# Kernel optimization log

Hardware: AMD Instinct MI355X
Metric: run time of the kernel (lower is better)

The kernel has to match this reference:

```python
"""Hybrid parallel-head-group backbone for a flow-matching / diffusion generator over latent tokens.

Two consecutive layers of one trunk. Every layer is a single sandwich-normalised, adaLN-modulated
mixer sub-layer whose mixing width (= D_MODEL) is split into three head groups that read the same
normalised input through ONE combined input projection and are merged by concatenation into ONE
output projection:
  A) differential attention (6 heads, two softmax maps per head, learned lambda, 2-D axial rotary)
  B) 2-D neighbourhood attention over the 64-wide latent grid (6 heads, clamped 8x16 window,
     learned relative-position bias), keys/values gathered per query grid row
  C) chunked gMLP spatial gating (4 channel groups, 128x128 position-mixing matrix per group,
     bidirectional)
Each branch also owns a SiLU gate path of its own width (Mamba-block style widening).
Context tokens form an un-noised prefix through the same weights, modulated by c_ctx, reading
only context; latent queries read their latent keys plus all context keys in one softmax.

Inputs:  x (BATCH, SEQ, D_MODEL), c (BATCH, D_MODEL), ctx (BATCH, CTX_LEN, D_MODEL), c_ctx (D_MODEL,),
         per-layer parameters stacked on a leading DEPTH axis.
Output:  latent stream (BATCH, SEQ, D_MODEL).
"""
import math
import jax
import jax.numpy as jnp
from jax import lax

D_MODEL = 2048
BATCH = 4
SEQ = 4096
DEPTH = 2

CTX_LEN = 256
GRID_W = 64
HEAD_DIM = 128
DA_WIDTH = 3 * D_MODEL // 8
NA_WIDTH = 3 * D_MODEL // 8
MLP_WIDTH = D_MODEL // 4
DA_HEADS = DA_WIDTH // HEAD_DIM
NA_HEADS = NA_WIDTH // HEAD_DIM
MLP_GROUPS = MLP_WIDTH // HEAD_DIM
DA_QK_DIM = HEAD_DIM // 2
NA_WIN_H = 8
NA_WIN_W = 16
CHUNK = 128
Q_BLOCK = 128
ROPE_BASE = 10000.0
EPS = 1e-6
IN_SIZES = (DA_WIDTH,) * 4 + (NA_WIDTH,) * 4 + (MLP_WIDTH,) * 3
IN_OFFSETS = tuple(sum(IN_SIZES[:i]) for i in range(len(IN_SIZES) + 1))
IN_WIDTH = IN_OFFSETS[-1]
MIX_WIDTH = DA_WIDTH + NA_WIDTH + MLP_WIDTH


def rms_norm(x, g):
    xf = x.astype(jnp.float32)
    y = xf * lax.rsqrt(jnp.mean(xf * xf, axis=-1, keepdims=True) + EPS)
    return (y * g.astype(jnp.float32)).astype(x.dtype)


def layer_norm(x, g, b):
    xf = x.astype(jnp.float32)
    mu = jnp.mean(xf, axis=-1, keepdims=True)
    xc = xf - mu
    y = xc * lax.rsqrt(jnp.mean(xc * xc, axis=-1, keepdims=True) + EPS)
    return (y * g.astype(jnp.float32) + b.astype(jnp.float32)).astype(x.dtype)


def _rotate(xp, ang):
    h = xp.shape[-1] // 2
    x1, x2 = xp[..., :h], xp[..., h:]
    cos, sin = jnp.cos(ang), jnp.sin(ang)
    return jnp.concatenate([x1 * cos - x2 * sin, x2 * cos + x1 * sin], axis=-1)


def rope_2d(x, row, col):
    n = x.shape[-1] // 4
    freqs = ROPE_BASE ** (-jnp.arange(n, dtype=jnp.float32) / n)
    ar = (row.astype(jnp.float32)[:, None] * freqs)[:, None, None, :]
    ac = (col.astype(jnp.float32)[:, None] * freqs)[:, None, None, :]
    xr = _rotate(x[..., :2 * n].astype(jnp.float32), ar)
    xc = _rotate(x[..., 2 * n:].astype(jnp.float32), ac)
    return jnp.concatenate([xr, xc], axis=-1).astype(x.dtype)


def diff_attn(q, k, v, lam):
    s = jnp.einsum('bqhid,bkhid->bhiqk', q, k).astype(jnp.float32) * (q.shape[-1] ** -0.5)
    p = jax.nn.softmax(s, axis=-1)
    a = p[:, :, 0] - lam * p[:, :, 1]
    return jnp.einsum('bhqk,bkhd->bqhd', a.astype(v.dtype), v)


def softmax_attn(q, k, v):
    s = jnp.einsum('bqhd,bkhd->bhqk', q, k).astype(jnp.float32) * (q.shape[-1] ** -0.5)
    p = jax.nn.softmax(s, axis=-1)
    return jnp.einsum('bhqk,bkhd->bqhd', p.astype(v.dtype), v)


def neighbourhood_attn(q, k, v, kc, vc, rpb):
    B, S, H, d = q.shape
    rows = S // GRID_W
    kh = min(NA_WIN_H, rows)
    kw = NA_WIN_W
    qg = q.reshape(B, rows, GRID_W, H, d)
    kg = k.reshape(B, rows, GRID_W, H, d)
    vg = v.reshape(B, rows, GRID_W, H, d)
    cols = jnp.arange(GRID_W)
    cs = jnp.clip(cols - kw // 2, 0, GRID_W - kw)
    colidx = cs[:, None] + jnp.arange(kw)[None, :]
    rel_col = colidx - cols[:, None] + (NA_WIN_W - 1)
    scale = d ** -0.5

    def one_row(r):
        rs = jnp.clip(r - kh // 2, 0, rows - kh)
        qr = lax.dynamic_index_in_dim(qg, r, axis=1, keepdims=False)
        kr = lax.dynamic_slice_in_dim(kg, rs, kh, axis=1)
        vr = lax.dynamic_slice_in_dim(vg, rs, kh, axis=1)
        kwin = kr[:, :, colidx]
        vwin = vr[:, :, colidx]
        rel_row = rs + jnp.arange(kh) - r + (NA_WIN_H - 1)
        bias = rpb[:, rel_row[None, :, None], rel_col[:, None, :]]
        s_loc = (jnp.einsum('bchd,bicjhd->bhcij', qr, kwin).astype(jnp.float32) * scale
                 + bias.astype(jnp.float32)[None])
        s_loc = s_loc.reshape(B, H, GRID_W, kh * kw)
        s_ctx = jnp.einsum('bchd,bnhd->bhcn', qr, kc).astype(jnp.float32) * scale
        p = jax.nn.softmax(jnp.concatenate([s_loc, s_ctx], axis=-1), axis=-1).astype(v.dtype)
        p_loc = p[..., :kh * kw].reshape(B, H, GRID_W, kh, kw)
        p_ctx = p[..., kh * kw:]
        return (jnp.einsum('bhcij,bicjhd->bchd', p_loc, vwin)
                + jnp.einsum('bhcn,bnhd->bchd', p_ctx, vc))

    out = lax.map(one_row, jnp.arange(rows))
    return out.transpose(1, 0, 2, 3, 4).reshape(B, S, H, d)


def spatial_gating(u, v, ln_g, ln_b, w_s, b_s):
    B, N, G, c = u.shape
    vn = layer_norm(v, ln_g, ln_b).reshape(B, N // CHUNK, CHUNK, G, c)
    mixed = jnp.einsum('gpq,bnqgc->bnpgc', w_s, vn) + b_s.T[None, None, :, :, None]
    return u * mixed.reshape(B, N, G, c)


def _split_cols(p):
    return [p[..., a:b] for a, b in zip(IN_OFFSETS[:-1], IN_OFFSETS[1:])]


def _branch_out(o, z, g, factor):
    return (rms_norm(o, g) * factor).reshape(z.shape) * jax.nn.silu(z)


def _mixer(h_a, h_n, h_m, z_a, z_n, z_m, w_out, da_g, na_g, mlp_g, lam_init):
    ya = _branch_out(h_a, z_a, da_g, 1.0 - lam_init)
    yn = _branch_out(h_n, z_n, na_g, 1.0)
    ym = _branch_out(h_m, z_m, mlp_g, 1.0)
    return jnp.concatenate([ya, yn, ym], axis=-1) @ w_out


def _layer(x, xc, c, c_ctx, ada_w, ada_b, pre_g, post_g, w_in, w_out,
           lam_q1, lam_k1, lam_q2, lam_k2, da_g, na_rpb, na_g,
           mlp_ln_g, mlp_ln_b, mlp_ws, mlp_bs, mlp_g, layer_idx, ctx_out):
    B, S, _ = x.shape
    C = xc.shape[1]
    lam_init = 0.8 - 0.6 * math.exp(-0.3 * layer_idx)
    lam = (jnp.exp(jnp.sum(lam_q1.astype(jnp.float32) * lam_k1.astype(jnp.float32)))
           - jnp.exp(jnp.sum(lam_q2.astype(jnp.float32) * lam_k2.astype(jnp.float32)))
           + lam_init)

    shift, scale, gate = jnp.split(jax.nn.silu(c) @ ada_w + ada_b, 3, axis=-1)
    shift_c, scale_c, gate_c = jnp.split(jax.nn.silu(c_ctx) @ ada_w + ada_b, 3, axis=-1)
    h = rms_norm(x, pre_g) * (1.0 + scale[:, None, :]) + shift[:, None, :]
    hc = rms_norm(xc, pre_g) * (1.0 + scale_c) + shift_c

    aq, ak, av, az, nq, nk, nv, nz, mu, mv, mz = _split_cols(h @ w_in)
    if ctx_out:
        caq, cak, cav, caz, cnq, cnk, cnv, cnz, cmu, cmv, cmz = _split_cols(hc @ w_in)
    else:
        cak, cav = jnp.split(hc @ w_in[:, IN_OFFSETS[1]:IN_OFFSETS[3]], 2, axis=-1)
        cnk, cnv = jnp.split(hc @ w_in[:, IN_OFFSETS[5]:IN_OFFSETS[7]], 2, axis=-1)

    pos = jnp.arange(S)
    row, col = pos // GRID_W, pos % GRID_W

    dq = rope_2d(aq.reshape(B, S, DA_HEADS, 2, DA_QK_DIM), row, col)
    dk = rope_2d(ak.reshape(B, S, DA_HEADS, 2, DA_QK_DIM), row, col)
    dv = av.reshape(B, S, DA_HEADS, HEAD_DIM)
    dkc = cak.reshape(B, C, DA_HEADS, 2, DA_QK_DIM)
    dvc = cav.reshape(B, C, DA_HEADS, HEAD_DIM)
    k_all = jnp.concatenate([dk, dkc], axis=1)
    v_all = jnp.concatenate([dv, dvc], axis=1)
    qb = dq.reshape(B, S // Q_BLOCK, Q_BLOCK, DA_HEADS, 2, DA_QK_DIM).swapaxes(0, 1)
    oa = lax.map(lambda qi: diff_attn(qi, k_all, v_all, lam), qb)
    oa = oa.swapaxes(0, 1).reshape(B, S, DA_HEADS, HEAD_DIM)

    nkc = cnk.reshape(B, C, NA_HEADS, HEAD_DIM)
    nvc = cnv.reshape(B, C, NA_HEADS, HEAD_DIM)
    on = neighbourhood_attn(nq.reshape(B, S, NA_HEADS, HEAD_DIM), nk.reshape(B, S, NA_HEADS, HEAD_DIM),
                            nv.reshape(B, S, NA_HEADS, HEAD_DIM), nkc, nvc, na_rpb)

    om = spatial_gating(jax.nn.gelu(mu).reshape(B, S, MLP_GROUPS, HEAD_DIM),
                        jax.nn.gelu(mv).reshape(B, S, MLP_GROUPS, HEAD_DIM),
                        mlp_ln_g, mlp_ln_b, mlp_ws, mlp_bs)

    y = _mixer(oa, on, om, az, nz, mz, w_out, da_g, na_g, mlp_g, lam_init)
    x = x + gate[:, None, :] * rms_norm(y, post_g)

    if ctx_out:
        oca = diff_attn(caq.reshape(B, C, DA_HEADS, 2, DA_QK_DIM), dkc, dvc, lam)
        ocn = softmax_attn(cnq.reshape(B, C, NA_HEADS, HEAD_DIM), nkc, nvc)
        ocm = spatial_gating(jax.nn.gelu(cmu).reshape(B, C, MLP_GROUPS, HEAD_DIM),
                             jax.nn.gelu(cmv).reshape(B, C, MLP_GROUPS, HEAD_DIM),
                             mlp_ln_g, mlp_ln_b, mlp_ws, mlp_bs)
        yc = _mixer(oca, ocn, ocm, caz, cnz, cmz, w_out, da_g, na_g, mlp_g, lam_init)
        xc = xc + gate_c * rms_norm(yc, post_g)
    return x, xc


def setup_inputs(seed: int = 0) -> dict:
    key = jax.random.key(seed)
    ks = jax.random.split(key, 24)
    n = jax.random.normal
    f = jnp.float32
    L, D = DEPTH, D_MODEL
    return {
        "x": n(ks[0], (BATCH, SEQ, D), f),
        "c": n(ks[1], (BATCH, D), f),
        "ctx": n(ks[2], (BATCH, CTX_LEN, D), f),
        "c_ctx": n(ks[3], (D,), f),
        "ada_w": n(ks[4], (L, D, 3 * D), f) * (0.5 * D ** -0.5),
        "ada_b": n(ks[5], (L, 3 * D), f) * 0.01,
        "pre_g": 1.0 + 0.05 * n(ks[6], (L, D), f),
        "post_g": 1.0 + 0.05 * n(ks[7], (L, D), f),
        "w_in": n(ks[8], (L, D, IN_WIDTH), f) * D ** -0.5,
        "w_out": n(ks[9], (L, MIX_WIDTH, D), f) * MIX_WIDTH ** -0.5,
        "lam_q1": 0.1 * n(ks[10], (L, DA_QK_DIM), f),
        "lam_k1": 0.1 * n(ks[11], (L, DA_QK_DIM), f),
        "lam_q2": 0.1 * n(ks[12], (L, DA_QK_DIM), f),
        "lam_k2": 0.1 * n(ks[13], (L, DA_QK_DIM), f),
        "da_g": 1.0 + 0.05 * n(ks[14], (L, HEAD_DIM), f),
        "na_rpb": 0.1 * n(ks[15], (L, NA_HEADS, 2 * NA_WIN_H - 1, 2 * NA_WIN_W - 1), f),
        "na_g": 1.0 + 0.05 * n(ks[16], (L, NA_HEADS, HEAD_DIM), f),
        "mlp_ln_g": 1.0 + 0.05 * n(ks[17], (L, MLP_GROUPS, HEAD_DIM), f),
        "mlp_ln_b": 0.02 * n(ks[18], (L, MLP_GROUPS, HEAD_DIM), f),
        "mlp_ws": n(ks[19], (L, MLP_GROUPS, CHUNK, CHUNK), f) * CHUNK ** -0.5,
        "mlp_bs": 1.0 + 0.05 * n(ks[20], (L, MLP_GROUPS, CHUNK), f),
        "mlp_g": 1.0 + 0.05 * n(ks[21], (L, MLP_GROUPS, HEAD_DIM), f),
    }


def reference(x, c, ctx, c_ctx, ada_w, ada_b, pre_g, post_g, w_in, w_out,
              lam_q1, lam_k1, lam_q2, lam_k2, da_g, na_rpb, na_g,
              mlp_ln_g, mlp_ln_b, mlp_ws, mlp_bs, mlp_g):
    xc = ctx
    for l in range(DEPTH):
        x, xc = _layer(x, xc, c, c_ctx, ada_w[l], ada_b[l], pre_g[l], post_g[l], w_in[l], w_out[l],
                       lam_q1[l], lam_k1[l], lam_q2[l], lam_k2[l], da_g[l], na_rpb[l], na_g[l],
                       mlp_ln_g[l], mlp_ln_b[l], mlp_ws[l], mlp_bs[l], mlp_g[l],
                       l, l < DEPTH - 1)
    return x
```

## Files before the change

kernel.hip:

```cpp
#include <hip/hip_runtime.h>
#include <hip/hip_cooperative_groups.h>
#include <cstdio>
#include <cstdint>
namespace cg = cooperative_groups;
#ifndef UNIT_MASK
#define UNIT_MASK 31
#endif

#ifndef MK_SINGLE
#define MK_SINGLE 1
#endif

#define LAS __attribute__((address_space(3)))
typedef unsigned short bf16_t;
typedef short bf16x8 __attribute__((ext_vector_type(8)));
typedef short s16x4 __attribute__((ext_vector_type(4)));
typedef float f32x2 __attribute__((ext_vector_type(2)));
typedef float f32x4 __attribute__((ext_vector_type(4)));
typedef float f32x8 __attribute__((ext_vector_type(8)));
typedef float f32x16 __attribute__((ext_vector_type(16)));
typedef unsigned u32x2 __attribute__((ext_vector_type(2)));
typedef unsigned u32x4 __attribute__((ext_vector_type(4)));

constexpr int DM = 2048, NB = 4, SEQ = 4096, CTXL = 256, NLAT = NB * SEQ, NCTX = NB * CTXL, MROWS = NLAT + NCTX;
constexpr int INW = 7680, LDP = INW, HD = 128;
constexpr int C_AQ = 0, C_AK = 768, C_AV = 1536, C_AZ = 2304, C_NQ = 3072, C_NK = 3840, C_NV = 4608, C_NZ = 5376, C_MU = 6144, C_MV = 6656, C_MZ = 7168;
constexpr float EPS = 1e-6f;
constexpr float LOG2E = 1.4426950408889634f;

constexpr size_t MiB = 1u << 20;
constexpr size_t WS_CTL = 0, CTL_BYTES = 1 * MiB;
constexpr size_t CTL_QCTR = 256;
constexpr size_t CTL_MOD = 4096;
constexpr size_t CTL_ROWSS = 262144;
constexpr size_t CTL_BAR = 524288;
constexpr size_t WS_TAB = 1 * MiB;
constexpr size_t WS_WSB = 1 * MiB + 65536;
constexpr size_t WS_WIN = 2 * MiB;
constexpr size_t WS_WOUT = 62 * MiB;
constexpr size_t WS_H = 78 * MiB;
constexpr size_t WS_XC1 = 146 * MiB;
constexpr size_t WS_P = 154 * MiB;
constexpr size_t WS_END = 409 * MiB;

constexpr int LDS_BYTES = 147456;
constexpr int MISC_OFF = 139264;

struct Params {
    const float *x, *c, *ctx, *c_ctx, *ada_w, *ada_b, *pre_g, *post_g, *w_in, *w_out, *lq1, *lk1, *lq2, *lk2, *da_g, *rpb, *na_g, *ln_g, *ln_b, *mws, *mbs, *mlp_g;
    float* out; unsigned char* ws; int ph_lo, ph_hi;
};

__device__ __forceinline__ unsigned cvt_pk_bf16(float lo, float hi) { unsigned r; asm volatile("v_cvt_pk_bf16_f32 %0, %1, %2" : "=v"(r) : "v"(lo), "v"(hi)); return r; }
__device__ __forceinline__ float bf_lo(unsigned w) { return __uint_as_float(w << 16); }
__device__ __forceinline__ float bf_hi(unsigned w) { return __uint_as_float(w & 0xffff0000u); }
__device__ __forceinline__ float wave_sum(float v) {
#pragma unroll
    for (int o = 1; o < 64; o <<= 1) v += __shfl_xor(v, o);
    return v;
}
__device__ __forceinline__ float silu_f(float z) { return z * __builtin_amdgcn_rcpf(1.0f + __builtin_amdgcn_exp2f(-z * LOG2E)); }
__device__ __forceinline__ float gelu_tanh(float x) {
    const float u = 0.7978845608028654f * (x + 0.044715f * x * x * x);
    return x * __builtin_amdgcn_rcpf(1.0f + __builtin_amdgcn_exp2f(-2.0f * LOG2E * u));
}

namespace pg8 {
constexpr int BM = 256, BK = 64, HALF = 128, HTB = HALF * BK * 2, STAGE_BYTES = 8 * HTB, NXCD = 8, WGM = 8;
__host__ __device__ __forceinline__ int lds_byte(int r, int c) { const int st = (r >> 4) * 2 + (c >> 5), rr = r & 15, cc = c & 31, ob = rr * 64 + cc * 2; return st * 1024 + (ob ^ (((ob >> 9) & 1) << 5)); }
__host__ __device__ __forceinline__ void stage_rc(int b, int& R, int& C) { const int st = b / 1024, sb = b % 1024, swz = sb ^ (((sb >> 9) & 1) << 5); R = (st >> 1) * 16 + swz / 64; C = (st & 1) * 32 + (swz % 64) / 2; }
__host__ __device__ __forceinline__ int perm32(int rho) { const int n = rho >> 4, i = rho & 15; return 8 * (i >> 2) + 4 * n + (i & 3); }

struct Unit { int pm, pn; };
struct Gemm { const bf16_t* A; const bf16_t* Bt; int K; };

struct Sched {
    int nM, nN, nwg, G, c, extra;
    __device__ void init(int nM_, int nN_, int G_, int c_, int extra_) { nM = nM_; nN = nN_; nwg = nM * nN; G = G_; c = c_; extra = extra_; }
    __device__ bool next(int i, Unit& u) const {
        const long L = (long)i * G + c;
        if (L < nwg) {
            int wgid = (int)L; { const int q = nwg / NXCD, r = nwg % NXCD, xcd = wgid % NXCD, off = wgid / NXCD; wgid = (xcd < r ? xcd * (q + 1) : r * (q + 1) + (xcd - r) * q) + off; }
            const int nig = WGM * nN, gid = wgid / nig, fm = gid * WGM, gsz = (nM - fm) < WGM ? (nM - fm) : WGM;
            u.pm = fm + ((wgid % nig) % gsz); u.pn = (wgid % nig) / gsz; return true;
        }
        const int e = (int)(L - nwg); if (e >= extra) return false;
        const int t = e >> 2; u.pm = 64 + (e & 3); u.pn = t < 6 ? 3 + t : 9 + t; return true;
    }
};

template <class Epi>
__device__ __forceinline__ void gemm_phase(LAS unsigned char* lds, const Gemm g, const Sched& S, const Epi& E) {
    const int tid = threadIdx.x, wid = __builtin_amdgcn_readfirstlane(tid >> 6), lane = tid & 63, wr = wid >> 2, wc = wid & 3, fr = lane & 15, fq = lane >> 4;
    const int K = g.K, nt = K / BK;
    unsigned voffA[2], voffB[2];
#pragma unroll
    for (int i = 0; i < 2; ++i) { int R, C; stage_rc(tid * 16 + i * 8192, R, C); const int Rb = Epi::PERM ? ((R & ~31) + perm32(R & 31)) : R;
        voffA[i] = (unsigned)(R * K + C) * 2u; voffB[i] = (unsigned)(Rb * K + C) * 2u; }
    const size_t kstep = (size_t)(BK * 2);
    const size_t hstep = (size_t)HALF * K * 2;
    const size_t tstep = 2 * hstep;
    const unsigned ldsw = (unsigned)wid * 1024u;
    const int aoff = lds_byte(wr * 64 + fr, fq * 8), boff = lds_byte(wc * 32 + fr, fq * 8);
#define PG8_SA(b, h) (((b) * 2 + (h)) * HTB)
#define PG8_SB(b, h) ((4 + (b) * 2 + (h)) * HTB)
#define PG8_STAGE(bufoff, gbase, voff) do { _Pragma("unroll") for (int _i = 0; _i < 2; ++_i) \
        __builtin_amdgcn_global_load_lds((const unsigned*)((const char*)(gbase) + (voff)[_i]), (LAS unsigned*)(lds + (bufoff) + ldsw + _i * 8192), 16, 0, 0); } while (0)
#define PG8_LDA(dst, b, h) do { _Pragma("unroll") for (int m = 0; m < 4; ++m) _Pragma("unroll") for (int k = 0; k < 2; ++k) dst[m][k] = *(const LAS bf16x8*)(lds + PG8_SA(b, h) + aoff + m * 2048 + k * 1024); } while (0)
#define PG8_LDB(dst, b, h) do { _Pragma("unroll") for (int n = 0; n < 2; ++n) _Pragma("unroll") for (int k = 0; k < 2; ++k) dst[n][k] = *(const LAS bf16x8*)(lds + PG8_SB(b, h) + boff + n * 2048 + k * 1024); } while (0)
#define PG8_MMA(ai, bj, At, Bt) do { __builtin_amdgcn_s_setprio(1); _Pragma("unroll") for (int m = 0; m < 4; ++m) _Pragma("unroll") for (int n = 0; n < 2; ++n) _Pragma("unroll") for (int k = 0; k < 2; ++k) \
        acc[ai][bj][m][n] = __builtin_amdgcn_mfma_f32_16x16x32_bf16(Bt[n][k], At[m][k], acc[ai][bj][m][n], 0, 0, 0); __builtin_amdgcn_s_setprio(0); } while (0)
#define PG8_WAIT_V(n) asm volatile("s_waitcnt vmcnt(" #n ")" ::: "memory")
#define PG8_WAIT_L(n) asm volatile("s_waitcnt lgkmcnt(" #n ")" ::: "memory")
#define PG8_BAR __builtin_amdgcn_s_barrier()
#define PG8_SCHED __builtin_amdgcn_sched_barrier(0)
    Unit cur, nxt; int ui = 0;
    if (!S.next(0, cur)) return;
    f32x4 acc[2][2][4][2];
#pragma unroll
    for (int a = 0; a < 2; ++a)
#pragma unroll
        for (int b = 0; b < 2; ++b)
#pragma unroll
            for (int m = 0; m < 4; ++m)
#pragma unroll
                for (int n = 0; n < 2; ++n) acc[a][b][m][n] = (f32x4){0.f, 0.f, 0.f, 0.f};
    bf16x8 At[4][2], B0[2][2], B1[2][2];
    const char* cA = (const char*)g.A + (size_t)cur.pm * tstep; const char* cB = (const char*)g.Bt + (size_t)cur.pn * tstep;
    PG8_STAGE(PG8_SB(0, 0), cB, voffB); PG8_STAGE(PG8_SB(0, 1), cB + hstep, voffB); PG8_STAGE(PG8_SA(0, 0), cA, voffA); PG8_STAGE(PG8_SA(0, 1), cA + hstep, voffA);
    if (wr == 1) PG8_BAR;
    PG8_WAIT_V(2); PG8_BAR;
    PG8_STAGE(PG8_SB(1, 0), cB + kstep, voffB); PG8_STAGE(PG8_SA(1, 0), cA + kstep, voffA); PG8_STAGE(PG8_SB(1, 1), cB + hstep + kstep, voffB);
    PG8_WAIT_V(6); PG8_BAR;
    for (;;) {
        const bool has_next = S.next(ui + 1, nxt);
        const char* nA = has_next ? (const char*)g.A + (size_t)nxt.pm * tstep : cA; const char* nB = has_next ? (const char*)g.Bt + (size_t)nxt.pn * tstep : cB;
        for (int t = 0; t < nt; t += 2) {
            const bool last = (t == nt - 2);
            const char* a1 = cA + (size_t)(t + 1) * kstep;
            const char* a2 = last ? nA : cA + (size_t)(t + 2) * kstep; const char* b2 = last ? nB : cB + (size_t)(t + 2) * kstep;
            const char* a3 = a2 + kstep; const char* b3 = b2 + kstep;
            PG8_LDB(B0, 0, 0); PG8_LDB(B1, 0, 1); PG8_SCHED; PG8_LDA(At, 0, 0); PG8_STAGE(PG8_SA(1, 1), a1 + hstep, voffA);
            PG8_WAIT_V(8); PG8_WAIT_L(0); PG8_BAR; PG8_MMA(0, 0, At, B0); PG8_MMA(0, 1, At, B1); PG8_BAR; PG8_SCHED;
            PG8_LDA(At, 0, 1); PG8_STAGE(PG8_SB(0, 0), b2, voffB); PG8_STAGE(PG8_SB(0, 1), b2 + hstep, voffB); PG8_STAGE(PG8_SA(0, 0), a2, voffA);
            PG8_WAIT_V(8); PG8_WAIT_L(0); PG8_BAR; PG8_MMA(1, 0, At, B0); PG8_MMA(1, 1, At, B1); PG8_BAR; PG8_SCHED;
            PG8_LDB(B0, 1, 0); PG8_LDB(B1, 1, 1); PG8_SCHED; PG8_LDA(At, 1, 0); PG8_STAGE(PG8_SA(0, 1), a2 + hstep, voffA);
            PG8_WAIT_V(8); PG8_WAIT_L(0); PG8_BAR; PG8_MMA(0, 0, At, B0); PG8_MMA(0, 1, At, B1); PG8_BAR; PG8_SCHED;
            PG8_LDA(At, 1, 1); PG8_STAGE(PG8_SB(1, 0), b3, voffB); PG8_STAGE(PG8_SB(1, 1), b3 + hstep, voffB); PG8_STAGE(PG8_SA(1, 0), a3, voffA);
            PG8_WAIT_V(8); PG8_WAIT_L(0); PG8_BAR; PG8_MMA(1, 0, At, B0); PG8_MMA(1, 1, At, B1); PG8_BAR; PG8_SCHED;
        }
        if (wr == 0) PG8_BAR;
        E(acc, cur, wr, wc, fr, fq);
        if (!has_next) break;
#pragma unroll
        for (int a = 0; a < 2; ++a)
#pragma unroll
            for (int b = 0; b < 2; ++b)
#pragma unroll
                for (int m = 0; m < 4; ++m)
#pragma unroll
                    for (int n = 0; n < 2; ++n) acc[a][b][m][n] = (f32x4){0.f, 0.f, 0.f, 0.f};
        cur = nxt; cA = nA; cB = nB; ++ui;
        if (wr == 1) PG8_BAR;
    }
    PG8_WAIT_V(0);
    PG8_BAR;
#undef PG8_SA
#undef PG8_SB
#undef PG8_STAGE
#undef PG8_LDA
#undef PG8_LDB
#undef PG8_MMA
#undef PG8_WAIT_V
#undef PG8_WAIT_L
#undef PG8_BAR
#undef PG8_SCHED
}

struct Epi1 {
    static constexpr bool PERM = true;
    bf16_t* O; const float* cs; const float* sn;
    __device__ __forceinline__ void operator()(const f32x4 (&acc)[2][2][4][2], const Unit& u, int wr, int wc, int fr, int fq) const {
        const int row0 = u.pm * BM + wr * 64 + fr, col0 = u.pn * BM + wc * 32 + 8 * fq;
        const bool rope = (u.pn < 6) && (u.pm < 64), gelu = (u.pn >= 24) && (u.pn < 28);
        const float sgn = (fq < 2) ? -1.f : 1.f;
#pragma unroll
        for (int ai = 0; ai < 2; ++ai)
#pragma unroll
            for (int m = 0; m < 4; ++m) {
                const int row = row0 + ai * HALF + m * 16;
                bf16_t* rowp = O + (size_t)row * LDP + col0;
                f32x4 c0 = {1.f, 1.f, 1.f, 1.f}, c1 = c0, s0 = {0.f, 0.f, 0.f, 0.f}, s1 = s0;
                if (rope) { const int s = row & (SEQ - 1); const int pos = (wc & 1) ? (s & 63) : (s >> 6); const int ti = pos * 16 + 8 * (fq & 1);
                    c0 = *(const f32x4*)(cs + ti); c1 = *(const f32x4*)(cs + ti + 4); s0 = *(const f32x4*)(sn + ti); s1 = *(const f32x4*)(sn + ti + 4);
                    s0 = s0 * sgn; s1 = s1 * sgn; }
#pragma unroll
                for (int bj = 0; bj < 2; ++bj) { f32x4 v0 = acc[ai][bj][m][0], v1 = acc[ai][bj][m][1];
                    if (rope) { f32x4 q0, q1;
#pragma unroll
                        for (int e = 0; e < 4; ++e) { q0[e] = __shfl_xor(v0[e], 32); q1[e] = __shfl_xor(v1[e], 32); }
                        v0 = v0 * c0 + q0 * s0; v1 = v1 * c1 + q1 * s1; }
                    if (gelu) {
#pragma unroll
                        for (int e = 0; e < 4; ++e) { v0[e] = gelu_tanh(v0[e]); v1[e] = gelu_tanh(v1[e]); } }
                    u32x4 w; w.x = cvt_pk_bf16(v0[0], v0[1]); w.y = cvt_pk_bf16(v0[2], v0[3]); w.z = cvt_pk_bf16(v1[0], v1[1]); w.w = cvt_pk_bf16(v1[2], v1[3]);
                    *(u32x4*)(rowp + bj * HALF) = w; } }
    }
};
struct Epi2 {
    static constexpr bool PERM = false;
    float* Yf; float* rowss;
    __device__ __forceinline__ void operator()(const f32x4 (&acc)[2][2][4][2], const Unit& u, int wr, int wc, int fr, int fq) const {
        const int row0 = u.pm * BM + wr * 64 + fr, col0 = u.pn * BM + wc * 32 + 4 * fq;
#pragma unroll
        for (int ai = 0; ai < 2; ++ai)
#pragma unroll
            for (int m = 0; m < 4; ++m) { const int row = row0 + ai * HALF + m * 16; float* rowp = Yf + (size_t)row * DM + col0; float ss = 0.f;
#pragma unroll
                for (int bj = 0; bj < 2; ++bj)
#pragma unroll
                    for (int n = 0; n < 2; ++n) { const f32x4 v = acc[ai][bj][m][n]; *(f32x4*)(rowp + bj * HALF + n * 16) = v; ss += (v[0] * v[0] + v[1] * v[1]) + (v[2] * v[2] + v[3] * v[3]); }
                ss += __shfl_xor(ss, 16); ss += __shfl_xor(ss, 32);
                if (fq == 0) atomicAdd(rowss + row, ss); }
    }
};
}

namespace att {
constexpr int SHM_V = 64 * 128 * 2, SHM_K = 64 * 128 * 2;
constexpr int WSF_OFF = 2 * SHM_V + 2 * SHM_K;
constexpr int BIAS_OFF = WSF_OFF + 2048;
constexpr int XS = 132;
constexpr float THR = 8.f;
#define KSWZ(row, colB) ((row) * 256 + ((colB) ^ (((row) & 7) << 4)))
#define SBAR() __builtin_amdgcn_sched_barrier(0)
__device__ __forceinline__ int crow(int r, int hi) { return (r & 3) + 8 * (r >> 2) + 4 * hi; }
__device__ __forceinline__ bf16x8 ld8(const bf16_t* p) { return *reinterpret_cast<const bf16x8*>(p); }

template <int MODE> struct ModeC { static constexpr float SC = (MODE == 0) ? 0.125f : 0.08838834764831845f; };

template <int MODE>
__device__ __forceinline__ void partialSM(f32x16& p0, f32x16& p1, float& m_reg, float& mn, float& alpha) {
    constexpr float C = ModeC<MODE>::SC * LOG2E;
    float pmax = p0[0];
#pragma unroll
    for (int r = 1; r < 16; ++r) pmax = fmaxf(pmax, p0[r]);
#pragma unroll
    for (int r = 0; r < 16; ++r) pmax = fmaxf(pmax, p1[r]);
    { auto rr = __builtin_amdgcn_permlane32_swap(__float_as_uint(pmax), __float_as_uint(pmax), false, false);
      pmax = fmaxf(__uint_as_float(rr[0]), __uint_as_float(rr[1])); }
    if (__builtin_expect(__all(pmax - m_reg <= THR / ModeC<MODE>::SC), 1)) { mn = m_reg; alpha = 1.f; }
    else { mn = fmaxf(m_reg, pmax); alpha = __builtin_amdgcn_exp2f((m_reg - mn) * C); m_reg = mn; }
    const float mnC = -mn * C;
#pragma unroll
    for (int r = 0; r < 16; ++r) p0[r] = fmaf(p0[r], C, mnC);
#pragma unroll
    for (int r = 0; r < 16; ++r) p1[r] = fmaf(p1[r], C, mnC);
#pragma unroll
    for (int r = 0; r < 16; ++r) p0[r] = __builtin_amdgcn_exp2f(p0[r]);
}
__device__ __forceinline__ void finishSM(f32x16& p0, f32x16& p1, float alpha, float& l_reg, bf16x8& pa0, bf16x8& pa1, bf16x8& pa2, bf16x8& pa3) {
#pragma unroll
    for (int r = 0; r < 16; ++r) p1[r] = __builtin_amdgcn_exp2f(p1[r]);
    float ps = 0;
#pragma unroll
    for (int r = 0; r < 16; ++r) ps += p0[r];
#pragma unroll
    for (int r = 0; r < 16; ++r) ps += p1[r];
    { auto rr = __builtin_amdgcn_permlane32_swap(__float_as_uint(ps), __float_as_uint(ps), false, false);
      ps = __uint_as_float(rr[0]) + __uint_as_float(rr[1]); }
    l_reg = l_reg * alpha + ps;
#define PK4(P, BASE, OUT) do { unsigned a0 = cvt_pk_bf16(P[BASE + 0], P[BASE + 1]), a1 = cvt_pk_bf16(P[BASE + 2], P[BASE + 3]);   \
    unsigned b0 = cvt_pk_bf16(P[BASE + 4], P[BASE + 5]), b1 = cvt_pk_bf16(P[BASE + 6], P[BASE + 7]);                              \
    auto r0 = __builtin_amdgcn_permlane32_swap(a0, b0, false, false); auto r1 = __builtin_amdgcn_permlane32_swap(a1, b1, false, false); \
    u32x4 w = {r0[0], r1[0], r0[1], r1[1]}; OUT = *reinterpret_cast<bf16x8*>(&w); } while (0)
    PK4(p0, 0, pa0); PK4(p0, 8, pa1); PK4(p1, 0, pa2); PK4(p1, 8, pa3);
#undef PK4
}
template <int ND0>
__device__ __forceinline__ void qkt(f32x16& p0, f32x16& p1, const LAS char* Ks, const bf16x8* qr, int r32, int hi, int dbase) {
    p0 = f32x16{}; p1 = f32x16{};
#pragma unroll
    for (int d0 = 0; d0 < ND0; ++d0) { const int cb = ((dbase + d0) * 16 + hi * 8) * 2;
        const bf16x8 b0 = *reinterpret_cast<const LAS bf16x8*>(Ks + KSWZ(r32, cb));
        const bf16x8 b1 = *reinterpret_cast<const LAS bf16x8*>(Ks + KSWZ(32 + r32, cb));
        p0 = __builtin_amdgcn_mfma_f32_32x32x16_bf16(b0, qr[d0], p0, 0, 0, 0);
        p1 = __builtin_amdgcn_mfma_f32_32x32x16_bf16(b1, qr[d0], p1, 0, 0, 0); }
}
__device__ __forceinline__ int v_st(int k, int c) { const int kk = (k & ~0xC) | ((k & 4) << 1) | ((k & 8) >> 1); return ((kk >> 3) * 4 + (c >> 5)) * 512 + ((kk & 7) * 32 + (c & 31)) * 2; }
__device__ __forceinline__ int v_rd_base(int lane) { return ((lane & 3) << 3) | (((lane >> 2) & 3) << 6) | (((lane >> 4) & 1) << 5) | (((lane >> 5) & 1) << 8); }
constexpr int v_rd_off(int d0, int ks, int half) { return d0 * 512 + ks * 4096 + half * 2048; }
template <int OFF> __device__ __forceinline__ s16x4 tr_read(int vb) {
    s16x4 r; asm volatile("ds_read_b64_tr_b16 %0, %1 offset:%2" : "=&v"(r) : "v"(vb), "i"(OFF) : "memory"); return r;
}
template <int D0> __device__ __forceinline__ void pv_one(f32x16& od, int vb, bf16x8 pa0, bf16x8 pa1, bf16x8 pa2, bf16x8 pa3) {
    const s16x4 l0 = tr_read<v_rd_off(D0, 0, 0)>(vb), h0 = tr_read<v_rd_off(D0, 0, 1)>(vb), l1 = tr_read<v_rd_off(D0, 1, 0)>(vb), h1 = tr_read<v_rd_off(D0, 1, 1)>(vb);
    const s16x4 l2 = tr_read<v_rd_off(D0, 2, 0)>(vb), h2 = tr_read<v_rd_off(D0, 2, 1)>(vb), l3 = tr_read<v_rd_off(D0, 3, 0)>(vb), h3 = tr_read<v_rd_off(D0, 3, 1)>(vb);
    asm volatile("s_waitcnt lgkmcnt(0)" ::: "memory"); SBAR();
#define PKV(L, H) (bf16x8){L[0], L[1], L[2], L[3], H[0], H[1], H[2], H[3]}
    od = __builtin_amdgcn_mfma_f32_32x32x16_bf16(pa0, PKV(l0, h0), od, 0, 0, 0);
    od = __builtin_amdgcn_mfma_f32_32x32x16_bf16(pa1, PKV(l1, h1), od, 0, 0, 0);
    od = __builtin_amdgcn_mfma_f32_32x32x16_bf16(pa2, PKV(l2, h2), od, 0, 0, 0);
    od = __builtin_amdgcn_mfma_f32_32x32x16_bf16(pa3, PKV(l3, h3), od, 0, 0, 0);
#undef PKV
}
__device__ __forceinline__ void pv_d0(f32x16* o, int vb, bf16x8 pa0, bf16x8 pa1, bf16x8 pa2, bf16x8 pa3) {
    pv_one<0>(o[0], vb, pa0, pa1, pa2, pa3); pv_one<1>(o[1], vb, pa0, pa1, pa2, pa3); pv_one<2>(o[2], vb, pa0, pa1, pa2, pa3); pv_one<3>(o[3], vb, pa0, pa1, pa2, pa3);
}

template <bool MLP>
__device__ __forceinline__ void final_pass(const LAS float* X, int nrows, const bf16_t* Z, bf16_t* Y, const float* g, float factor, const bf16_t* U, const float* rowb) {
    for (int idx = threadIdx.x; idx < nrows * 4; idx += 512) {
        const int row = idx >> 2, seg = idx & 3;
        f32x4 x[8];
#pragma unroll
        for (int i = 0; i < 8; ++i) x[i] = *reinterpret_cast<const LAS f32x4*>(X + row * XS + seg * 32 + 4 * i);
        if (MLP) { const float rb = rowb[row]; const u32x4* up = reinterpret_cast<const u32x4*>(U + (size_t)row * LDP + seg * 32);
#pragma unroll
            for (int i = 0; i < 4; ++i) { const u32x4 w = up[i];
                x[2 * i][0] = (x[2 * i][0] + rb) * bf_lo(w.x); x[2 * i][1] = (x[2 * i][1] + rb) * bf_hi(w.x); x[2 * i][2] = (x[2 * i][2] + rb) * bf_lo(w.y); x[2 * i][3] = (x[2 * i][3] + rb) * bf_hi(w.y);
                x[2 * i + 1][0] = (x[2 * i + 1][0] + rb) * bf_lo(w.z); x[2 * i + 1][1] = (x[2 * i + 1][1] + rb) * bf_hi(w.z); x[2 * i + 1][2] = (x[2 * i + 1][2] + rb) * bf_lo(w.w); x[2 * i + 1][3] = (x[2 * i + 1][3] + rb) * bf_hi(w.w); } }
        float ss = 0.f;
#pragma unroll
        for (int i = 0; i < 8; ++i) ss += (x[i][0] * x[i][0] + x[i][1] * x[i][1]) + (x[i][2] * x[i][2] + x[i][3] * x[i][3]);
        ss += __shfl_xor(ss, 1); ss += __shfl_xor(ss, 2);
        const float rstd = __builtin_amdgcn_rsqf(ss * (1.0f / 128.0f) + EPS) * factor;
        const u32x4* zp = reinterpret_cast<const u32x4*>(Z + (size_t)row * LDP + seg * 32);
        const f32x4* gp = reinterpret_cast<const f32x4*>(g + seg * 32);
        u32x4* yp = reinterpret_cast<u32x4*>(Y + (size_t)row * DM + seg * 32);
#pragma unroll
        for (int i = 0; i < 4; ++i) { const u32x4 w = zp[i]; const f32x4 g0 = gp[2 * i], g1 = gp[2 * i + 1]; const f32x4 a = x[2 * i], b = x[2 * i + 1];
            u32x4 o;
            o.x = cvt_pk_bf16(a[0] * rstd * g0[0] * silu_f(bf_lo(w.x)), a[1] * rstd * g0[1] * silu_f(bf_hi(w.x)));
            o.y = cvt_pk_bf16(a[2] * rstd * g0[2] * silu_f(bf_lo(w.y)), a[3] * rstd * g0[3] * silu_f(bf_hi(w.y)));
            o.z = cvt_pk_bf16(b[0] * rstd * g1[0] * silu_f(bf_lo(w.z)), b[1] * rstd * g1[1] * silu_f(bf_hi(w.z)));
            o.w = cvt_pk_bf16(b[2] * rstd * g1[2] * silu_f(bf_lo(w.w)), b[3] * rstd * g1[3] * silu_f(bf_hi(w.w)));
            yp[i] = o; }
    }
}

struct AttnArgs {
    const bf16_t* Q;
    const bf16_t *K1, *K2, *V1, *V2;
    int n1, n2, NT;
    int R0, kfirst;
    const float* rpb;
    const bf16_t* Z; bf16_t* Y; const float* g; float factor, lam;
};
template <int MODE>
__device__ __forceinline__ void attn_epilogue(LAS char* lds, const AttnArgs& a, f32x16 (&o)[4], float l_reg, LAS float* li_l, int map, int qg, int r32, int hi) {
    if (hi == 0) li_l[r32] = l_reg; asm volatile("s_waitcnt lgkmcnt(0)" ::: "memory");
    float rli[16];
#pragma unroll
    for (int r = 0; r < 16; ++r) rli[r] = __builtin_amdgcn_rcpf(li_l[crow(r, hi)]);
    __syncthreads();
    LAS float* X = (LAS float*)lds;
    if (MODE != 0 || map == 0) {
#pragma unroll
        for (int r = 0; r < 16; ++r)
#pragma unroll
            for (int d0 = 0; d0 < 4; ++d0) X[(qg * 32 + crow(r, hi)) * XS + d0 * 32 + r32] = o[d0][r] * rli[r];
    }
    __syncthreads();
    if (MODE == 0) {
        if (map == 1) {
#pragma unroll
            for (int r = 0; r < 16; ++r)
#pragma unroll
                for (int d0 = 0; d0 < 4; ++d0) { LAS float* xp = X + (qg * 32 + crow(r, hi)) * XS + d0 * 32 + r32; *xp = *xp - a.lam * (o[d0][r] * rli[r]); }
        }
        __syncthreads();
    }
    final_pass<false>(X, (MODE == 0) ? 128 : 256, a.Z, a.Y, a.g, a.factor, nullptr, nullptr);
    __syncthreads();
}
template <int MODE>
__device__ __forceinline__ void attn_unit(LAS char* lds, const AttnArgs& a) {
    constexpr int ND0 = (MODE == 0) ? 4 : 8;
    constexpr float SC = ModeC<MODE>::SC;
    int tid_ = threadIdx.x; asm volatile("" : "+v"(tid_));
    const int tid = tid_, wid = __builtin_amdgcn_readfirstlane(tid >> 6), lane = tid & 63, r32 = lane & 31, hi = lane >> 5;
    const int map = (MODE == 0) ? (wid >> 2) : 0, qg = (MODE == 0) ? (wid & 3) : wid;
    LAS char* V_lds = lds; LAS char* K_lds = lds + 2 * SHM_V;
    LAS float* wsf = (LAS float*)(lds + WSF_OFF) + wid * 64; LAS float* li_l = wsf; LAS float* al_l = wsf + 32;
    LAS float* bias_l = (LAS float*)(lds + BIAS_OFF);
    float m_reg = -1e30f, l_reg = 0; f32x16 o[4] = {}; bf16x8 qr[ND0];
    const bf16_t* Qw = a.Q + (size_t)(qg * 32 + r32) * LDP + map * 64 + hi * 8;
#pragma unroll
    for (int d0 = 0; d0 < ND0; ++d0) qr[d0] = ld8(Qw + d0 * 16);
    const int nr = a.R0 + (wid >> 1), nqc = 32 * (wid & 1) + r32;
    const int ncs = min(max(nqc - 8, 0), 48), nrs = min(max(nr - 4, 0), 56);
    if (MODE == 1) { if (tid < 465) bias_l[tid] = a.rpb[tid] * (1.0f / SC); }
    const int sr = tid >> 4, sc = (tid & 15) * 8, vst0 = v_st(sr, sc), vst1 = v_st(32 + sr, sc);
    const int vb0 = (int)(uintptr_t)V_lds + v_rd_base(lane);
    const int n1 = a.n1, n2 = a.n2, NT = a.NT;
    struct { bf16x8 vs0, vs1, ks0, ks1; } sr_[2];
#define TILE_PTRS(j) const int _j = (j); const int _j2 = min(_j - n1, n2 - 1); \
    const bf16_t* _Kt = (_j < n1) ? a.K1 + (size_t)_j * 64 * LDP : a.K2 + (size_t)_j2 * 64 * LDP; \
    const bf16_t* _Vt = (_j < n1) ? a.V1 + (size_t)_j * 64 * LDP : a.V2 + (size_t)_j2 * 64 * LDP;
#define SLOAD(i, j) do { TILE_PTRS(j); sr_[i].vs0 = ld8(_Vt + (size_t)sr * LDP + sc); sr_[i].vs1 = ld8(_Vt + (size_t)(32 + sr) * LDP + sc); \
    sr_[i].ks0 = ld8(_Kt + (size_t)sr * LDP + sc); sr_[i].ks1 = ld8(_Kt + (size_t)(32 + sr) * LDP + sc); } while (0)
#define SWRITE(b, i) do { *(LAS bf16x8*)(V_lds + (b) * SHM_V + vst0) = sr_[i].vs0; *(LAS bf16x8*)(V_lds + (b) * SHM_V + vst1) = sr_[i].vs1; const int kc = sc * 2; \
    *(LAS bf16x8*)(K_lds + (b) * SHM_K + KSWZ(sr, kc)) = sr_[i].ks0; *(LAS bf16x8*)(K_lds + (b) * SHM_K + KSWZ(32 + sr, kc)) = sr_[i].ks1; } while (0)
#define SWAIT() asm volatile("s_waitcnt vmcnt(4)" ::: "memory")
#define RESC(al) do { if (__any((al) < 1.f)) { if (hi == 0) al_l[r32] = (al); asm volatile("s_waitcnt lgkmcnt(0)" ::: "memory"); \
    _Pragma("unroll") for (int d = 0; d < 4; ++d) _Pragma("unroll") for (int r = 0; r < 16; ++r) o[d][r] *= al_l[crow(r, hi)]; } } while (0)
#define ACT(j) ((MODE != 1) ? true : (((j) < n1) ? ((a.kfirst + (j)) >= nrs && (a.kfirst + (j)) <= nrs + 7) : ((j) < n1 + n2)))
#define NAMASK(P0, P1, j) do { if (MODE == 1 && (j) < n1) { const int rel = (a.kfirst + (j)) - nr + 7; const LAS float* bl = bias_l + rel * 31 + 15 - nqc; \
    _Pragma("unroll") for (int r = 0; r < 16; ++r) { const int kc0 = crow(r, hi), kc1 = 32 + kc0; \
        const bool v0 = (unsigned)(kc0 - ncs) < 16u, v1 = (unsigned)(kc1 - ncs) < 16u; \
        const float bb0 = bl[min(max(kc0, nqc - 15), nqc + 15)], bb1 = bl[min(max(kc1, nqc - 15), nqc + 15)]; \
        P0[r] = v0 ? P0[r] + bb0 : -1e30f; P1[r] = v1 ? P1[r] + bb1 : -1e30f; } } } while (0)
    f32x16 pA0, pA1, pB0, pB1; float mnA = 0.f, mnB = 0.f, alA = 1.f, alB = 1.f; bf16x8 pa0, pa1, pa2, pa3;
    bool actA, actB;
    SLOAD(0, 0); asm volatile("s_waitcnt vmcnt(0)" ::: "memory"); SWRITE(0, 0); __syncthreads();
    actA = ACT(0);
    if (actA) { qkt<ND0>(pA0, pA1, K_lds, qr, r32, hi, map * 4); NAMASK(pA0, pA1, 0); partialSM<MODE>(pA0, pA1, m_reg, mnA, alA); } else { alA = 1.f; }
    SLOAD(1, 1); if (2 < NT) SLOAD(0, 2);
    SWAIT(); SWRITE(1, 1); __syncthreads();
    for (int j = 1; j + 1 < NT; j += 2) {
        actB = ACT(j);
        SBAR(); if (actB) { qkt<ND0>(pB0, pB1, K_lds + SHM_K, qr, r32, hi, map * 4); NAMASK(pB0, pB1, j); }
        if (actA) finishSM(pA0, pA1, alA, l_reg, pa0, pa1, pa2, pa3); SBAR();
        SLOAD(1, j + 2); SBAR();
        if (actA) pv_d0(o, vb0, pa0, pa1, pa2, pa3);
        if (actB) partialSM<MODE>(pB0, pB1, m_reg, mnB, alB); else alB = 1.f;
        __syncthreads(); SWAIT(); SWRITE(0, 0);
        RESC(alB); __syncthreads();
        actA = ACT(j + 1);
        SBAR(); if (actA) { qkt<ND0>(pA0, pA1, K_lds, qr, r32, hi, map * 4); NAMASK(pA0, pA1, j + 1); }
        if (actB) finishSM(pB0, pB1, alB, l_reg, pa0, pa1, pa2, pa3); SBAR();
        if (j + 3 < NT) SLOAD(0, j + 3); SBAR();
        if (actB) pv_d0(o, vb0 + SHM_V, pa0, pa1, pa2, pa3);
        if (actA) partialSM<MODE>(pA0, pA1, m_reg, mnA, alA); else alA = 1.f;
        __syncthreads(); SWAIT(); SWRITE(1, 1);
        RESC(alA); __syncthreads();
    }
    actB = ACT(NT - 1);
    SBAR(); if (actB) { qkt<ND0>(pB0, pB1, K_lds + SHM_K, qr, r32, hi, map * 4); NAMASK(pB0, pB1, NT - 1); }
    if (actA) finishSM(pA0, pA1, alA, l_reg, pa0, pa1, pa2, pa3); SBAR();
    if (actA) pv_d0(o, vb0, pa0, pa1, pa2, pa3);
    if (actB) partialSM<MODE>(pB0, pB1, m_reg, mnB, alB); else alB = 1.f;
    __syncthreads(); RESC(alB);
    if (actB) { finishSM(pB0, pB1, alB, l_reg, pa0, pa1, pa2, pa3); SBAR(); pv_d0(o, vb0 + SHM_V, pa0, pa1, pa2, pa3); }
    asm volatile("s_waitcnt vmcnt(0)" ::: "memory");
    attn_epilogue<MODE>(lds, a, o, l_reg, li_l, map, qg, r32, hi);
#undef TILE_PTRS
#undef SLOAD
#undef SWRITE
#undef SWAIT
#undef RESC
#undef ACT
#undef NAMASK
}

__device__ __forceinline__ void na_unit(LAS char* lds, const AttnArgs& a) {
    constexpr float SC = ModeC<1>::SC;
    int tid_ = threadIdx.x; asm volatile("" : "+v"(tid_));
    const int tid = tid_, wid = __builtin_amdgcn_readfirstlane(tid >> 6), lane = tid & 63, r32 = lane & 31, hi = lane >> 5;
    LAS char* V_lds = lds; LAS char* K_lds = lds + 2 * SHM_V;
    LAS float* wsf = (LAS float*)(lds + WSF_OFF) + wid * 64; LAS float* li_l = wsf; LAS float* al_l = wsf + 32;
    LAS float* bias_l = (LAS float*)(lds + BIAS_OFF);
    float m_reg = -1e30f, l_reg = 0; f32x16 o[4] = {}; bf16x8 qr[8];
    const bf16_t* Qw = a.Q + (size_t)(wid * 32 + r32) * LDP + hi * 8;
#pragma unroll
    for (int d0 = 0; d0 < 8; ++d0) qr[d0] = ld8(Qw + d0 * 16);
    const int nr = a.R0 + (wid >> 1), nqc = 32 * (wid & 1) + r32;
    const int ncs = min(max(nqc - 8, 0), 48), nrs = min(max(nr - 4, 0), 56);
    if (tid < 465) bias_l[tid] = a.rpb[tid] * (1.0f / SC);
    const int sr = tid >> 4, sc = (tid & 15) * 8, vst0 = v_st(sr, sc), vst1 = v_st(32 + sr, sc);
    const int vb0 = (int)(uintptr_t)V_lds + v_rd_base(lane);
    const int n1 = a.n1, NT = a.n1 + a.n2;
    bf16x8 vs0, vs1, ks0, ks1;
#define NA_SLOAD(j) do { const int _j = (j); const bf16_t* _Kt = (_j < n1) ? a.K1 + (size_t)_j * 64 * LDP : a.K2 + (size_t)(_j - n1) * 64 * LDP; \
    const bf16_t* _Vt = (_j < n1) ? a.V1 + (size_t)_j * 64 * LDP : a.V2 + (size_t)(_j - n1) * 64 * LDP; \
    vs0 = ld8(_Vt + (size_t)sr * LDP + sc); vs1 = ld8(_Vt + (size_t)(32 + sr) * LDP + sc); ks0 = ld8(_Kt + (size_t)sr * LDP + sc); ks1 = ld8(_Kt + (size_t)(32 + sr) * LDP + sc); } while (0)
    NA_SLOAD(0);
    for (int j = 0; j < NT; ++j) {
        const int buf = j & 1;
        { const int kc = sc * 2;
          *(LAS bf16x8*)(V_lds + buf * SHM_V + vst0) = vs0; *(LAS bf16x8*)(V_lds + buf * SHM_V + vst1) = vs1;
          *(LAS bf16x8*)(K_lds + buf * SHM_K + KSWZ(sr, kc)) = ks0; *(LAS bf16x8*)(K_lds + buf * SHM_K + KSWZ(32 + sr, kc)) = ks1; }
        if (j + 1 < NT) NA_SLOAD(j + 1);
        __syncthreads();
        const int kr = a.kfirst + j;
        const bool loc = j < n1;
        const bool act = loc ? (kr >= nrs && kr <= nrs + 7) : true;
        if (act) {
            f32x16 p0, p1; float mn, al; bf16x8 pa0, pa1, pa2, pa3;
            qkt<8>(p0, p1, K_lds + buf * SHM_K, qr, r32, hi, 0);
            if (loc) {
                const int rel = kr - nr + 7; const LAS float* bl = bias_l + rel * 31 + 15 - nqc;
#pragma unroll
                for (int r = 0; r < 16; ++r) { const int kc0 = crow(r, hi);
                    const bool v0 = (unsigned)(kc0 - ncs) < 16u; const float bb0 = bl[min(max(kc0, nqc - 15), nqc + 15)];
                    p0[r] = v0 ? p0[r] + bb0 : -1e30f; }
                asm volatile("" ::: "memory");
#pragma unroll
                for (int r = 0; r < 16; ++r) { const int kc1 = 32 + crow(r, hi);
                    const bool v1 = (unsigned)(kc1 - ncs) < 16u; const float bb1 = bl[min(max(kc1, nqc - 15), nqc + 15)];
                    p1[r] = v1 ? p1[r] + bb1 : -1e30f; }
            }
            partialSM<1>(p0, p1, m_reg, mn, al);
            if (__any(al < 1.f)) { if (hi == 0) al_l[r32] = al; asm volatile("s_waitcnt lgkmcnt(0)" ::: "memory");
#pragma unroll
                for (int d = 0; d < 4; ++d)
#pragma unroll
                    for (int r = 0; r < 16; ++r) o[d][r] *= al_l[crow(r, hi)]; }
            finishSM(p0, p1, al, l_reg, pa0, pa1, pa2, pa3);
            pv_d0(o, vb0 + buf * SHM_V, pa0, pa1, pa2, pa3);
        }
    }
#undef NA_SLOAD
    attn_epilogue<1>(lds, a, o, l_reg, li_l, 0, wid, r32, hi);
}

struct MlpArgs { const bf16_t* Prow; bf16_t* Yrow; const bf16_t* Wsb; const float *lng, *lnb, *bs, *mg; int g; };
__device__ __forceinline__ void mlp_unit(LAS char* lds, const MlpArgs& a) {
    int tid_ = threadIdx.x; asm volatile("" : "+v"(tid_));
    const int tid = tid_, wid = __builtin_amdgcn_readfirstlane(tid >> 6), lane = tid & 63, r32 = lane & 31, hi = lane >> 5;
    const int sr = tid >> 4, sc = (tid & 15) * 8, g = a.g;
    const f32x4 lg0 = *(const f32x4*)(a.lng + g * 128 + sc), lg1 = *(const f32x4*)(a.lng + g * 128 + sc + 4);
    const f32x4 lb0 = *(const f32x4*)(a.lnb + g * 128 + sc), lb1 = *(const f32x4*)(a.lnb + g * 128 + sc + 4);
#pragma unroll
    for (int t = 0; t < 4; ++t) {
        const int q = t * 32 + sr;
        const u32x4 w = *(const u32x4*)(a.Prow + (size_t)q * LDP + C_MV + g * 128 + sc);
        float v[8] = {bf_lo(w.x), bf_hi(w.x), bf_lo(w.y), bf_hi(w.y), bf_lo(w.z), bf_hi(w.z), bf_lo(w.w), bf_hi(w.w)};
        float s = 0.f;
#pragma unroll
        for (int e = 0; e < 8; ++e) s += v[e];
        s += __shfl_xor(s, 1); s += __shfl_xor(s, 2); s += __shfl_xor(s, 4); s += __shfl_xor(s, 8);
        const float mu = s * (1.0f / 128.0f); float qq = 0.f;
#pragma unroll
        for (int e = 0; e < 8; ++e) { v[e] -= mu; qq += v[e] * v[e]; }
        qq += __shfl_xor(qq, 1); qq += __shfl_xor(qq, 2); qq += __shfl_xor(qq, 4); qq += __shfl_xor(qq, 8);
        const float rstd = __builtin_amdgcn_rsqf(qq * (1.0f / 128.0f) + EPS);
        u32x4 ow;
        ow.x = cvt_pk_bf16(v[0] * rstd * lg0[0] + lb0[0], v[1] * rstd * lg0[1] + lb0[1]); ow.y = cvt_pk_bf16(v[2] * rstd * lg0[2] + lb0[2], v[3] * rstd * lg0[3] + lb0[3]);
        ow.z = cvt_pk_bf16(v[4] * rstd * lg1[0] + lb1[0], v[5] * rstd * lg1[1] + lb1[1]); ow.w = cvt_pk_bf16(v[6] * rstd * lg1[2] + lb1[2], v[7] * rstd * lg1[3] + lb1[3]);
        *(LAS u32x4*)(lds + (q >> 6) * SHM_V + v_st(q & 63, sc)) = ow;
    }
    const int prow0 = 32 * (wid & 3), dsel = wid >> 2;
    bf16x8 pa[8];
    const bf16_t* wp = a.Wsb + ((size_t)(g * 128 + prow0 + r32)) * 128 + 8 * hi;
#pragma unroll
    for (int s = 0; s < 8; ++s) pa[s] = ld8(wp + 16 * s);
    __syncthreads();
    f32x16 o0 = {}, o1 = {};
    const int vb0 = (int)(uintptr_t)lds + v_rd_base(lane);
    if (dsel == 0) { pv_one<0>(o0, vb0, pa[0], pa[1], pa[2], pa[3]); pv_one<1>(o1, vb0, pa[0], pa[1], pa[2], pa[3]);
                     pv_one<0>(o0, vb0 + SHM_V, pa[4], pa[5], pa[6], pa[7]); pv_one<1>(o1, vb0 + SHM_V, pa[4], pa[5], pa[6], pa[7]); }
    else           { pv_one<2>(o0, vb0, pa[0], pa[1], pa[2], pa[3]); pv_one<3>(o1, vb0, pa[0], pa[1], pa[2], pa[3]);
                     pv_one<2>(o0, vb0 + SHM_V, pa[4], pa[5], pa[6], pa[7]); pv_one<3>(o1, vb0 + SHM_V, pa[4], pa[5], pa[6], pa[7]); }
    __syncthreads();
    LAS float* X = (LAS float*)lds;
#pragma unroll
    for (int r = 0; r < 16; ++r) { X[(prow0 + crow(r, hi)) * XS + (2 * dsel) * 32 + r32] = o0[r]; X[(prow0 + crow(r, hi)) * XS + (2 * dsel + 1) * 32 + r32] = o1[r]; }
    __syncthreads();
    final_pass<true>(X, 128, a.Prow + C_MZ + g * 128, a.Yrow + 1536 + g * 128, a.mg + g * 128, 1.0f, a.Prow + C_MU + g * 128, a.bs + g * 128);
    __syncthreads();
}
}

__device__ __forceinline__ void p0_transpose_item(const float* W, int K, int N, bf16_t* WT, LAS float* scr, int item, int lane) {
    const int nblk = N / 32, kb = item / nblk, nb = item % nblk, k0 = 64 * kb, n0 = 32 * nb;
#pragma unroll 8
    for (int i = 0; i < 32; ++i) { const int kk = 2 * i + (lane >> 5); scr[kk * 33 + (lane & 31)] = W[(size_t)(k0 + kk) * N + n0 + (lane & 31)]; }
    asm volatile("s_waitcnt lgkmcnt(0)" ::: "memory");
    const int c = lane & 7;
#pragma unroll
    for (int j = 0; j < 4; ++j) { const int n = (lane >> 3) + 8 * j; const LAS float* s = scr + (8 * c) * 33 + n;
        u32x4 o; o.x = cvt_pk_bf16(s[0 * 33], s[1 * 33]); o.y = cvt_pk_bf16(s[2 * 33], s[3 * 33]); o.z = cvt_pk_bf16(s[4 * 33], s[5 * 33]); o.w = cvt_pk_bf16(s[6 * 33], s[7 * 33]);
        *(u32x4*)(WT + (size_t)(n0 + n) * K + k0 + 8 * c) = o; }
    asm volatile("s_waitcnt lgkmcnt(0)" ::: "memory");
}

__device__ __forceinline__ void phase0(const Params& p, LAS unsigned char* lds, int tid, int lane, int wave) {
    const int gw = blockIdx.x * 8 + wave, ngw = gridDim.x * 8;
    unsigned char* ws = p.ws;
    LAS float* scr = (LAS float*)(lds + wave * 16384);
    bf16_t* WinT = (bf16_t*)(ws + WS_WIN); bf16_t* WoutT = (bf16_t*)(ws + WS_WOUT);
    constexpr int I_IN = (DM / 64) * (INW / 32), I_OUT = (DM / 64) * (DM / 32), I_L = I_IN + I_OUT;
    for (int it = gw; it < 2 * I_L; it += ngw) {
        const int l = it / I_L, r = it % I_L;
        if (r < I_IN) p0_transpose_item(p.w_in + (size_t)l * DM * INW, DM, INW, WinT + (size_t)l * INW * DM, scr, r, lane);
        else p0_transpose_item(p.w_out + (size_t)l * DM * DM, DM, DM, WoutT + (size_t)l * DM * DM, scr, r - I_IN, lane);
    }
    float* mod = (float*)(ws + WS_CTL + CTL_MOD);
    for (int it = gw; it < 768; it += ngw) {
        const int l = it / 384, r = it % 384, kc = r / 24, nc = r % 24;
        const float* W = p.ada_w + (size_t)l * DM * 6144 + nc * 256 + lane * 4;
        f32x4 acc[5];
#pragma unroll
        for (int b = 0; b < 5; ++b) acc[b] = (f32x4){0.f, 0.f, 0.f, 0.f};
        for (int half = 0; half < 2; ++half) {
            const int k0 = kc * 128 + half * 64;
            float sv[5];
#pragma unroll
            for (int b = 0; b < 4; ++b) sv[b] = silu_f(p.c[b * DM + k0 + lane]);
            sv[4] = silu_f(p.c_ctx[k0 + lane]);
#pragma unroll 8
            for (int kk = 0; kk < 64; ++kk) {
                const f32x4 w4 = *(const f32x4*)(W + (size_t)(k0 + kk) * 6144);
#pragma unroll
                for (int b = 0; b < 5; ++b) { const float s = __uint_as_float(__builtin_amdgcn_readlane(__float_as_uint(sv[b]), kk)); acc[b] += w4 * s; }
            }
        }
        if (kc == 0) { const f32x4 bv = *(const f32x4*)(p.ada_b + l * 6144 + nc * 256 + lane * 4);
#pragma unroll
            for (int b = 0; b < 5; ++b) acc[b] += bv; }
#pragma unroll
        for (int b = 0; b < 5; ++b) { float* dst = mod + ((size_t)(l * 5 + b)) * 6144 + nc * 256 + lane * 4;
#pragma unroll
            for (int e = 0; e < 4; ++e) atomicAdd(dst + e, acc[b][e]); }
    }
    float* tab = (float*)(ws + WS_TAB);
    if (gw == ngw - 1) {
        for (int idx = lane; idx < 1024; idx += 64) { const int pos = idx >> 4, i = idx & 15;
            const float freq = powf(10000.0f, -(float)i / 16.0f); const float ang = (float)pos * freq;
            tab[idx] = cosf(ang); tab[1024 + idx] = sinf(ang); }
    }
    if (gw == ngw - 2) {
        for (int l = 0; l < 2; ++l) {
            const float s1 = wave_sum(p.lq1[l * 64 + lane] * p.lk1[l * 64 + lane]), s2 = wave_sum(p.lq2[l * 64 + lane] * p.lk2[l * 64 + lane]);
            const float lam_init = 0.8f - 0.6f * expf(-0.3f * (float)l);
            if (lane == 0) tab[2048 + l] = expf(s1) - expf(s2) + lam_init;
        }
    }
    { bf16_t* wsb = (bf16_t*)(ws + WS_WSB); const int gt = blockIdx.x * 512 + tid;
      if (gt < 16384) { const f32x4 a = *(const f32x4*)(p.mws + gt * 8), b = *(const f32x4*)(p.mws + gt * 8 + 4);
          u32x4 o; o.x = cvt_pk_bf16(a[0], a[1]); o.y = cvt_pk_bf16(a[2], a[3]); o.z = cvt_pk_bf16(b[0], b[1]); o.w = cvt_pk_bf16(b[2], b[3]); *(u32x4*)(wsb + gt * 8) = o; } }
}

template <int L>
__device__ __forceinline__ void norm_phase(const Params& p, int lane, int wave) {
    const int gw = blockIdx.x * 8 + wave, ngw = gridDim.x * 8;
    unsigned char* ws = p.ws;
    const float* mod = (const float*)(ws + WS_CTL + CTL_MOD);
    const float* rowss = (const float*)(ws + WS_CTL + CTL_ROWSS);
    const float* Yf = (const float*)(ws + WS_P);
    float* XC1 = (float*)(ws + WS_XC1);
    bf16_t* H = (bf16_t*)(ws + WS_H);
    const int nrows = (L == 0) ? MROWS : ((L == 1) ? MROWS : NLAT);
    for (int row = gw; row < nrows; row += ngw) {
        const bool isctx = row >= NLAT; const int b = isctx ? 4 : (row >> 12);
        const float* xin;
        if (L == 0) xin = isctx ? p.ctx + (size_t)(row - NLAT) * DM : p.x + (size_t)row * DM;
        else if (L == 1) xin = isctx ? p.ctx + (size_t)(row - NLAT) * DM : p.x + (size_t)row * DM;
        else xin = p.out + (size_t)row * DM;
        f32x4 v[8];
#pragma unroll
        for (int j = 0; j < 8; ++j) v[j] = *(const f32x4*)(xin + 4 * lane + 256 * j);
        if (L >= 1) {
            const int lp = L - 1;
            const float rs = __builtin_amdgcn_rsqf(rowss[lp * MROWS + row] * (1.0f / DM) + EPS);
            const float* gate = mod + ((size_t)(lp * 5 + b)) * 6144 + 4096;
            const float* pg = p.post_g + lp * DM;
            float* xo = (L == 2) ? p.out + (size_t)row * DM : (isctx ? XC1 + (size_t)(row - NLAT) * DM : p.out + (size_t)row * DM);
#pragma unroll
            for (int j = 0; j < 8; ++j) { const int cidx = 4 * lane + 256 * j;
                const f32x4 y = *(const f32x4*)(Yf + (size_t)row * DM + cidx), gt = *(const f32x4*)(gate + cidx), g4 = *(const f32x4*)(pg + cidx);
                v[j] = v[j] + gt * (y * rs) * g4;
                *(f32x4*)(xo + cidx) = v[j]; }
        }
        if (L <= 1) {
            float ss = 0.f;
#pragma unroll
            for (int j = 0; j < 8; ++j) ss += (v[j][0] * v[j][0] + v[j][1] * v[j][1]) + (v[j][2] * v[j][2] + v[j][3] * v[j][3]);
            ss = wave_sum(ss);
            const float rstd = __builtin_amdgcn_rsqf(ss * (1.0f / DM) + EPS);
            const float* shift = mod + ((size_t)(L * 5 + b)) * 6144; const float* scale = shift + 2048; const float* pg = p.pre_g + L * DM;
#pragma unroll
            for (int j = 0; j < 8; ++j) { const int cidx = 4 * lane + 256 * j;
                const f32x4 sh = *(const f32x4*)(shift + cidx), scv = *(const f32x4*)(scale + cidx), g4 = *(const f32x4*)(pg + cidx);
                const f32x4 hv = (v[j] * rstd) * g4 * (scv + 1.0f) + sh;
                u32x2 w; w.x = cvt_pk_bf16(hv[0], hv[1]); w.y = cvt_pk_bf16(hv[2], hv[3]);
                *(u32x2*)(H + (size_t)row * DM + cidx) = w; }
        }
    }
}

template <int L>
__device__ __forceinline__ void mixer_phase(const Params& p, LAS unsigned char* lds8, int tid) {
    LAS char* lds = (LAS char*)lds8;
    unsigned char* ws = p.ws;
    const bf16_t* P = (const bf16_t*)(ws + WS_P);
    bf16_t* Y = (bf16_t*)(ws + WS_H);
    const float* tab = (const float*)(ws + WS_TAB);
    const float lam = tab[2048 + L];
    const float lam_init = (L == 0) ? 0.2f : 0.35550906759096926f;
    unsigned* qctr = (unsigned*)(ws + WS_CTL + CTL_QCTR) + 64 * L;
    volatile LAS unsigned* misc = (volatile LAS unsigned*)(lds8 + MISC_OFF);
    constexpr int N_DIFF = NB * 6 * 32, N_NA = NB * 6 * 16, N_DIFFC = (L == 0) ? NB * 6 * 2 : 0, N_SMC = (L == 0) ? NB * 6 : 0, N_MLP = NB * 32 * 4, N_MLPC = (L == 0) ? NB * 2 * 4 : 0;
    constexpr int NU = N_DIFF + N_NA + N_DIFFC + N_SMC + N_MLP + N_MLPC;
#define PULL() do { if (tid == 0) misc[0] = atomicAdd(qctr, 1u); __syncthreads(); u = (int)misc[0]; __syncthreads(); } while (0)
    int u; PULL();
    constexpr int E_DIFF = N_DIFF, E_NA = E_DIFF + N_NA, E_DIFFC = E_NA + N_DIFFC, E_SMC = E_DIFFC + N_SMC;
    while ((UNIT_MASK & 1) && u < E_DIFF) {
        const int qb = u & 31, h = (u >> 5) % 6, b = u / 192;
        att::AttnArgs a{};
        const size_t t0 = (size_t)b * SEQ, tq = t0 + qb * 128, tc = (size_t)NLAT + b * CTXL;
        a.Q = P + tq * LDP + C_AQ + h * HD;
        a.K1 = P + t0 * LDP + C_AK + h * HD; a.K2 = P + tc * LDP + C_AK + h * HD;
        a.V1 = P + t0 * LDP + C_AV + h * HD; a.V2 = P + tc * LDP + C_AV + h * HD;
        a.n1 = 64; a.n2 = 4; a.NT = 68;
        a.Z = P + tq * LDP + C_AZ + h * HD; a.Y = Y + tq * DM + h * HD; a.g = p.da_g + L * HD; a.factor = 1.0f - lam_init; a.lam = lam;
        att::attn_unit<0>(lds, a);
        PULL();
    }
    while ((UNIT_MASK & 2) && u >= E_DIFF && u < E_NA) {
        const int v = u - E_DIFF; const int g4 = v & 15, h = (v >> 4) % 6, b = v / 96;
        att::AttnArgs a{};
        const int R0 = 4 * g4, kfirst = min(max(R0 - 4, 0), 56), klast = min(max(R0 - 1, 0), 56) + 7, nloc = klast - kfirst + 1;
        const size_t t0 = (size_t)b * SEQ, tq = t0 + R0 * 64, tk = t0 + kfirst * 64, tc = (size_t)NLAT + b * CTXL;
        a.Q = P + tq * LDP + C_NQ + h * HD;
        a.K1 = P + tk * LDP + C_NK + h * HD; a.K2 = P + tc * LDP + C_NK + h * HD;
        a.V1 = P + tk * LDP + C_NV + h * HD; a.V2 = P + tc * LDP + C_NV + h * HD;
        a.n1 = nloc; a.n2 = 4; a.NT = nloc + 4;
        a.R0 = R0; a.kfirst = kfirst; a.rpb = p.rpb + ((size_t)(L * 6 + h)) * 465;
        a.Z = P + tq * LDP + C_NZ + h * HD; a.Y = Y + tq * DM + 768 + h * HD; a.g = p.na_g + (L * 6 + h) * HD; a.factor = 1.0f; a.lam = 0.f;
        att::na_unit(lds, a);
        PULL();
    }
    while ((UNIT_MASK & 4) && L == 0 && u >= E_NA && u < E_DIFFC) {
        const int v = u - E_NA; const int qb = v & 1, h = (v >> 1) % 6, b = v / 12;
        att::AttnArgs a{};
        const size_t tc = (size_t)NLAT + b * CTXL, tq = tc + qb * 128;
        a.Q = P + tq * LDP + C_AQ + h * HD;
        a.K1 = P + tc * LDP + C_AK + h * HD; a.K2 = a.K1; a.V1 = P + tc * LDP + C_AV + h * HD; a.V2 = a.V1;
        a.n1 = 4; a.n2 = 1; a.NT = 4;
        a.Z = P + tq * LDP + C_AZ + h * HD; a.Y = Y + tq * DM + h * HD; a.g = p.da_g + L * HD; a.factor = 1.0f - lam_init; a.lam = lam;
        att::attn_unit<0>(lds, a);
        PULL();
    }
    while ((UNIT_MASK & 8) && L == 0 && u >= E_DIFFC && u < E_SMC) {
        const int v = u - E_DIFFC; const int h = v % 6, b = v / 6;
        att::AttnArgs a{};
        const size_t tc = (size_t)NLAT + b * CTXL;
        a.Q = P + tc * LDP + C_NQ + h * HD;
        a.K1 = P + tc * LDP + C_NK + h * HD; a.K2 = a.K1; a.V1 = P + tc * LDP + C_NV + h * HD; a.V2 = a.V1;
        a.n1 = 4; a.n2 = 1; a.NT = 4;
        a.Z = P + tc * LDP + C_NZ + h * HD; a.Y = Y + tc * DM + 768 + h * HD; a.g = p.na_g + (L * 6 + h) * HD; a.factor = 1.0f; a.lam = 0.f;
        att::attn_unit<2>(lds, a);
        PULL();
    }
    while ((UNIT_MASK & 16) && u >= E_SMC && u < NU) {
        const int v = u - E_SMC;
        att::MlpArgs m{};
        size_t t0;
        if (v < N_MLP) { const int g = v & 3, ch = (v >> 2) & 31, b = v >> 7; t0 = (size_t)b * SEQ + ch * 128; m.g = g; }
        else { const int w = v - N_MLP; const int g = w & 3, ch = (w >> 2) & 1, b = w >> 3; t0 = (size_t)NLAT + b * CTXL + ch * 128; m.g = g; }
        m.Prow = P + t0 * LDP; m.Yrow = Y + t0 * DM; m.Wsb = (const bf16_t*)(ws + WS_WSB) + (size_t)L * 4 * 128 * 128;
        m.lng = p.ln_g + L * 512; m.lnb = p.ln_b + L * 512; m.bs = p.mbs + L * 512; m.mg = p.mlp_g + L * 512;
        att::mlp_unit(lds, m);
        PULL();
    }
#undef PULL
}

#define XB_TMO      128
#define XB_XCNT(j)  (256  + 64 * (j))
#define XB_XSUB(j)  (1280 + 64 * (j))
#define XB_XGEN(j)  (2304 + 64 * (j))
#define XB_TOP      3328
#define XB_TOPGEN   3392
#define XCD_BAR_WORDS 3456
#define XB_SPIN_CAP (1u << 22)
__device__ __forceinline__ unsigned xb_ld(unsigned* p)              { return __hip_atomic_load(p, __ATOMIC_RELAXED, __HIP_MEMORY_SCOPE_AGENT); }
__device__ __forceinline__ unsigned xb_add(unsigned* p, unsigned v) { return __hip_atomic_fetch_add(p, v, __ATOMIC_RELAXED, __HIP_MEMORY_SCOPE_AGENT); }
__device__ __forceinline__ unsigned xb_xcc_id() { return (unsigned)__builtin_amdgcn_s_getreg((3 << 11) | 20) & 0xFu; }
#define XB_SPIN(cond, bar) do { unsigned _sp = 0; while (cond) { __builtin_amdgcn_s_sleep(1); \
    if ((++_sp & 255u) == 0u) { if (xb_ld(&(bar)[XB_TMO])) break; if (_sp > XB_SPIN_CAP) { atomicAdd(&(bar)[XB_TMO], 1u); break; } } } } while (0)
struct XcdBarrier { unsigned* bar; unsigned x; volatile LAS unsigned* st; };
__device__ __forceinline__ XcdBarrier xcd_barrier_post(unsigned* bar, volatile LAS unsigned* st) {
    XcdBarrier b; b.bar = bar; b.x = xb_xcc_id(); b.st = st;
    if (threadIdx.x == 0) (void)xb_add(&bar[XB_XCNT(b.x)], 1u);
    return b;
}
__device__ __forceinline__ void xcd_barrier_complete(unsigned* bar, unsigned x, unsigned& nloc, unsigned& nx) {
    const unsigned G = gridDim.x * gridDim.y * gridDim.z;
    unsigned sum, cnt, mine, sp = 0u;
    for (;;) {
        sum = 0u; cnt = 0u; mine = 0u;
#pragma unroll
        for (unsigned j = 0; j < 16; ++j) { const unsigned c = xb_ld(&bar[XB_XCNT(j)]); sum += c; cnt += (c > 0u) ? 1u : 0u; mine = (j == x) ? c : mine; }
        if (sum == G) break;
        __builtin_amdgcn_s_sleep(1);
        if ((++sp & 255u) == 0u) { if (xb_ld(&bar[XB_TMO])) break; if (sp > XB_SPIN_CAP) { atomicAdd(&bar[XB_TMO], 1u); break; } }
    }
    nloc = mine > 0u ? mine : 1u; nx = cnt > 0u ? cnt : 1u;
}
__device__ __forceinline__ void xcd_barrier(const XcdBarrier& b) {
    asm volatile("s_waitcnt vmcnt(0)" ::: "memory");
    __syncthreads();
    if (threadIdx.x == 0) {
        unsigned* bar = b.bar;
        __builtin_amdgcn_s_waitcnt(0);
        unsigned nloc = b.st[0], nx = b.st[1];
        if (nloc == 0u) { xcd_barrier_complete(bar, b.x, nloc, nx); b.st[0] = nloc; b.st[1] = nx; }
        const unsigned old = xb_add(&bar[XB_XSUB(b.x)], 1u);
        const unsigned gen = old / nloc;
        if (old + 1u == (gen + 1u) * nloc) {
            __builtin_amdgcn_fence(__ATOMIC_RELEASE, "agent");
            asm volatile("s_waitcnt vmcnt(0)" ::: "memory");
            const unsigned og = xb_add(&bar[XB_TOP], 1u);
            const unsigned tg = og / nx;
            if (og + 1u == (tg + 1u) * nx) xb_add(&bar[XB_TOPGEN], 1u);
            else XB_SPIN(xb_ld(&bar[XB_TOPGEN]) == tg, bar);
            __builtin_amdgcn_fence(__ATOMIC_ACQUIRE, "agent");
            xb_add(&bar[XB_XGEN(b.x)], 1u);
            asm volatile("s_waitcnt vmcnt(0)" ::: "memory");
        } else {
            XB_SPIN(xb_ld(&bar[XB_XGEN(b.x)]) == gen, bar);
            __builtin_amdgcn_fence(__ATOMIC_ACQUIRE, "agent");
            asm volatile("s_waitcnt vmcnt(0)" ::: "memory");
        }
    }
    __syncthreads();
}

__global__ void __launch_bounds__(512, 2) mega_fwd(Params p) {
    extern __shared__ __attribute__((aligned(16))) unsigned char lds_raw[];
    LAS unsigned char* lds = (LAS unsigned char*)lds_raw;
    cg::grid_group grid = cg::this_grid();
    const int tid = threadIdx.x, lane = tid & 63, wave = __builtin_amdgcn_readfirstlane(tid >> 6);
    unsigned char* ws = p.ws;
    const int lo = p.ph_lo, hi = p.ph_hi;
    volatile LAS unsigned* MISC = (volatile LAS unsigned*)(lds + MISC_OFF);
    if (tid < 64) MISC[tid] = 0u;
    __syncthreads();
    XcdBarrier bar = xcd_barrier_post((unsigned*)(ws + WS_CTL + CTL_BAR), MISC + 8);
#ifndef PH_MASK
#define PH_MASK 0x3ff
#endif
#define IN(k) (((PH_MASK >> (k)) & 1) && lo <= (k) && (k) < hi)
#define SEAM(k) do { if (IN(k) && IN((k) + 1)) { if ((k) == 0) grid.sync(); else xcd_barrier(bar); } } while (0)
    if (IN(0)) phase0(p, lds, tid, lane, wave);
    SEAM(0);
    if (IN(1)) norm_phase<0>(p, lane, wave);
    SEAM(1);
    if (IN(2)) { pg8::Gemm g{(const bf16_t*)(ws + WS_H), (const bf16_t*)(ws + WS_WIN), DM}; pg8::Sched S; S.init(68, 30, gridDim.x, blockIdx.x, 0);
        pg8::Epi1 E{(bf16_t*)(ws + WS_P), (const float*)(ws + WS_TAB), (const float*)(ws + WS_TAB) + 1024}; pg8::gemm_phase<pg8::Epi1>(lds, g, S, E); }
    SEAM(2);
    if (IN(3)) mixer_phase<0>(p, lds, tid);
    SEAM(3);
    if (IN(4)) { pg8::Gemm g{(const bf16_t*)(ws + WS_H), (const bf16_t*)(ws + WS_WOUT), DM}; pg8::Sched S; S.init(68, 8, gridDim.x, blockIdx.x, 0);
        pg8::Epi2 E{(float*)(ws + WS_P), (float*)(ws + WS_CTL + CTL_ROWSS)}; pg8::gemm_phase<pg8::Epi2>(lds, g, S, E); }
    SEAM(4);
    if (IN(5)) norm_phase<1>(p, lane, wave);
    SEAM(5);
    if (IN(6)) { pg8::Gemm g{(const bf16_t*)(ws + WS_H), (const bf16_t*)(ws + WS_WIN) + (size_t)INW * DM, DM}; pg8::Sched S; S.init(64, 30, gridDim.x, blockIdx.x, 48);
        pg8::Epi1 E{(bf16_t*)(ws + WS_P), (const float*)(ws + WS_TAB), (const float*)(ws + WS_TAB) + 1024}; pg8::gemm_phase<pg8::Epi1>(lds, g, S, E); }
    SEAM(6);
    if (IN(7)) mixer_phase<1>(p, lds, tid);
    SEAM(7);
    if (IN(8)) { pg8::Gemm g{(const bf16_t*)(ws + WS_H), (const bf16_t*)(ws + WS_WOUT) + (size_t)DM * DM, DM}; pg8::Sched S; S.init(64, 8, gridDim.x, blockIdx.x, 0);
        pg8::Epi2 E{(float*)(ws + WS_P), (float*)(ws + WS_CTL + CTL_ROWSS) + MROWS}; pg8::gemm_phase<pg8::Epi2>(lds, g, S, E); }
    SEAM(8);
    if (IN(9)) norm_phase<2>(p, lane, wave);
#undef IN
#undef SEAM
}

extern "C" void kernel_launch(void* const* d_in, const int* in_sizes, int n_in, void* d_out, int out_size, void* d_ws, size_t ws_size, hipStream_t stream) {
    static int grid = 0;
    if (grid == 0) {
        if (n_in != 22 || out_size != NLAT * DM || ws_size < WS_END) { fprintf(stderr, "kernel_launch: unexpected shapes (n_in %d out %d ws %zu)\n", n_in, out_size, ws_size); grid = -1; return; }
        int dev = 0, cus = 0, per_cu = 0;
        if (hipGetDevice(&dev) != hipSuccess || hipDeviceGetAttribute(&cus, hipDeviceAttributeMultiprocessorCount, dev) != hipSuccess) { grid = -1; return; }
        if (hipFuncSetAttribute((const void*)mega_fwd, hipFuncAttributeMaxDynamicSharedMemorySize, LDS_BYTES) != hipSuccess) { fprintf(stderr, "kernel_launch: hipFuncSetAttribute failed\n"); grid = -1; return; }
        if (hipOccupancyMaxActiveBlocksPerMultiprocessor(&per_cu, (const void*)mega_fwd, 512, LDS_BYTES) != hipSuccess || per_cu < 1) { fprintf(stderr, "kernel_launch: occupancy query says %d\n", per_cu); per_cu = 1; }
        (void)hipGetLastError();
        grid = cus * 1;
    }
    if (grid < 0) return;
    (void)hipMemsetAsync((char*)d_ws + WS_CTL, 0, CTL_BYTES, stream);
    Params p{};
    p.x = (const float*)d_in[0]; p.c = (const float*)d_in[1]; p.ctx = (const float*)d_in[2]; p.c_ctx = (const float*)d_in[3]; p.ada_w = (const float*)d_in[4]; p.ada_b = (const float*)d_in[5];
    p.pre_g = (const float*)d_in[6]; p.post_g = (const float*)d_in[7]; p.w_in = (const float*)d_in[8]; p.w_out = (const float*)d_in[9];
    p.lq1 = (const float*)d_in[10]; p.lk1 = (const float*)d_in[11]; p.lq2 = (const float*)d_in[12]; p.lk2 = (const float*)d_in[13];
    p.da_g = (const float*)d_in[14]; p.rpb = (const float*)d_in[15]; p.na_g = (const float*)d_in[16]; p.ln_g = (const float*)d_in[17]; p.ln_b = (const float*)d_in[18];
    p.mws = (const float*)d_in[19]; p.mbs = (const float*)d_in[20]; p.mlp_g = (const float*)d_in[21];
    p.out = (float*)d_out; p.ws = (unsigned char*)d_ws;
#if MK_SINGLE
    p.ph_lo = 0; p.ph_hi = 10;
    { void* args[] = {&p}; hipError_t e = hipLaunchCooperativeKernel((const void*)mega_fwd, dim3(grid), dim3(512), args, LDS_BYTES, stream);
      if (e != hipSuccess) fprintf(stderr, "kernel_launch: cooperative launch failed: %s (grid %d)\n", hipGetErrorString(e), grid); }
#else
    for (int ph = 0; ph < 10; ++ph) { p.ph_lo = ph; p.ph_hi = ph + 1; void* args[] = {&p};
        hipError_t e = hipLaunchCooperativeKernel((const void*)mega_fwd, dim3(grid), dim3(512), args, LDS_BYTES, stream);
        if (e != hipSuccess) { fprintf(stderr, "kernel_launch: launch %d failed: %s (grid %d)\n", ph, hipGetErrorString(e), grid); break; } }
#endif
}
```

Baseline: 2.566 ms.

## Store output-projection results in bf16 and restructure attention softmax pipeline

The output-projection epilogue now writes bf16 instead of fp32 into a new Y0 buffer (layer 0) and the P buffer (layer 1). The norm phases rebuild the residual from the original inputs plus both bf16 projection outputs, so the fp32 residual and context intermediates are no longer written and read back, cutting memory traffic. The attention inner loop drops the per-tile activity and neighbourhood-mask logic and splits softmax into max, scale and exp steps interleaved with the per-slice PV MFMAs. Debug options for duplicating phases and an XCD barrier in place of grid.sync are also added. The risks are extra bf16 rounding on the projection outputs and possible breakage if the generic attention path still served the masked mode.

Result: faster. 2.446 ms (-4.7%).

```diff
diff --git a/kernel.hip b/kernel.hip
--- a/kernel.hip
+++ b/kernel.hip
@@ -5,6 +5,12 @@
 namespace cg = cooperative_groups;
 #ifndef UNIT_MASK
 #define UNIT_MASK 31
+#endif
+#ifndef DUP_PHASE
+#define DUP_PHASE -1
+#endif
+#ifndef DUP_UMASK
+#define DUP_UMASK 31
 #endif
 
 #ifndef MK_SINGLE
@@ -41,7 +47,8 @@
 constexpr size_t WS_H = 78 * MiB;
 constexpr size_t WS_XC1 = 146 * MiB;
 constexpr size_t WS_P = 154 * MiB;
-constexpr size_t WS_END = 409 * MiB;
+constexpr size_t WS_Y0 = 409 * MiB;
+constexpr size_t WS_END = 477 * MiB;
 
 constexpr int LDS_BYTES = 147456;
 constexpr int MISC_OFF = 139264;
@@ -208,18 +215,19 @@
     }
 };
 struct Epi2 {
-    static constexpr bool PERM = false;
-    float* Yf; float* rowss;
+    static constexpr bool PERM = true;
+    bf16_t* Yb; float* rowss;
     __device__ __forceinline__ void operator()(const f32x4 (&acc)[2][2][4][2], const Unit& u, int wr, int wc, int fr, int fq) const {
-        const int row0 = u.pm * BM + wr * 64 + fr, col0 = u.pn * BM + wc * 32 + 4 * fq;
+        const int row0 = u.pm * BM + wr * 64 + fr, col0 = u.pn * BM + wc * 32 + 8 * fq;
 #pragma unroll
         for (int ai = 0; ai < 2; ++ai)
 #pragma unroll
-            for (int m = 0; m < 4; ++m) { const int row = row0 + ai * HALF + m * 16; float* rowp = Yf + (size_t)row * DM + col0; float ss = 0.f;
-#pragma unroll
-                for (int bj = 0; bj < 2; ++bj)
-#pragma unroll
-                    for (int n = 0; n < 2; ++n) { const f32x4 v = acc[ai][bj][m][n]; *(f32x4*)(rowp + bj * HALF + n * 16) = v; ss += (v[0] * v[0] + v[1] * v[1]) + (v[2] * v[2] + v[3] * v[3]); }
+            for (int m = 0; m < 4; ++m) { const int row = row0 + ai * HALF + m * 16; bf16_t* rowp = Yb + (size_t)row * DM + col0; float ss = 0.f;
+#pragma unroll
+                for (int bj = 0; bj < 2; ++bj) { const f32x4 v0 = acc[ai][bj][m][0], v1 = acc[ai][bj][m][1];
+                    ss += (v0[0] * v0[0] + v0[1] * v0[1]) + (v0[2] * v0[2] + v0[3] * v0[3]) + (v1[0] * v1[0] + v1[1] * v1[1]) + (v1[2] * v1[2] + v1[3] * v1[3]);
+                    u32x4 w; w.x = cvt_pk_bf16(v0[0], v0[1]); w.y = cvt_pk_bf16(v0[2], v0[3]); w.z = cvt_pk_bf16(v1[0], v1[1]); w.w = cvt_pk_bf16(v1[2], v1[3]);
+                    *(u32x4*)(rowp + bj * HALF) = w; }
                 ss += __shfl_xor(ss, 16); ss += __shfl_xor(ss, 32);
                 if (fq == 0) atomicAdd(rowss + row, ss); }
     }
@@ -277,6 +285,47 @@
     PK4(p0, 0, pa0); PK4(p0, 8, pa1); PK4(p1, 0, pa2); PK4(p1, 8, pa3);
 #undef PK4
 }
+template <int MODE>
+__device__ __forceinline__ void sm_max(const f32x16& p0, const f32x16& p1, float& m_reg, float& mnC, float& alpha) {
+    constexpr float C = ModeC<MODE>::SC * LOG2E;
+    float pmax = p0[0];
+#pragma unroll
+    for (int r = 1; r < 16; ++r) pmax = fmaxf(pmax, p0[r]);
+#pragma unroll
+    for (int r = 0; r < 16; ++r) pmax = fmaxf(pmax, p1[r]);
+    { auto rr = __builtin_amdgcn_permlane32_swap(__float_as_uint(pmax), __float_as_uint(pmax), false, false);
+      pmax = fmaxf(__uint_as_float(rr[0]), __uint_as_float(rr[1])); }
+    const bool keep = __all(pmax - m_reg <= THR / ModeC<MODE>::SC);
+    const float mn = keep ? m_reg : fmaxf(m_reg, pmax);
+    alpha = __builtin_amdgcn_exp2f((m_reg - mn) * C);
+    m_reg = mn; mnC = -mn * C;
+}
+template <int MODE>
+__device__ __forceinline__ void sm_scale(f32x16& p, float mnC) {
+    constexpr float C = ModeC<MODE>::SC * LOG2E;
+#pragma unroll
+    for (int r = 0; r < 16; ++r) p[r] = fmaf(p[r], C, mnC);
+}
+__device__ __forceinline__ void sm_exp(f32x16& p) {
+#pragma unroll
+    for (int r = 0; r < 16; ++r) p[r] = __builtin_amdgcn_exp2f(p[r]);
+}
+__device__ __forceinline__ void sm_finish(f32x16& p0, f32x16& p1, float alpha, float& l_reg, bf16x8& pa0, bf16x8& pa1, bf16x8& pa2, bf16x8& pa3) {
+    float ps = 0;
+#pragma unroll
+    for (int r = 0; r < 16; ++r) ps += p0[r];
+#pragma unroll
+    for (int r = 0; r < 16; ++r) ps += p1[r];
+    { auto rr = __builtin_amdgcn_permlane32_swap(__float_as_uint(ps), __float_as_uint(ps), false, false);
+      ps = __uint_as_float(rr[0]) + __uint_as_float(rr[1]); }
+    l_reg = l_reg * alpha + ps;
+#define PK4(P, BASE, OUT) do { unsigned a0 = cvt_pk_bf16(P[BASE + 0], P[BASE + 1]), a1 = cvt_pk_bf16(P[BASE + 2], P[BASE + 3]);   \
+    unsigned b0 = cvt_pk_bf16(P[BASE + 4], P[BASE + 5]), b1 = cvt_pk_bf16(P[BASE + 6], P[BASE + 7]);                              \
+    auto r0 = __builtin_amdgcn_permlane32_swap(a0, b0, false, false); auto r1 = __builtin_amdgcn_permlane32_swap(a1, b1, false, false); \
+    u32x4 w = {r0[0], r1[0], r0[1], r1[1]}; OUT = *reinterpret_cast<bf16x8*>(&w); } while (0)
+    PK4(p0, 0, pa0); PK4(p0, 8, pa1); PK4(p1, 0, pa2); PK4(p1, 8, pa3);
+#undef PK4
+}
 template <int ND0>
 __device__ __forceinline__ void qkt(f32x16& p0, f32x16& p1, const LAS char* Ks, const bf16x8* qr, int r32, int hi, int dbase) {
     p0 = f32x16{}; p1 = f32x16{};
@@ -310,7 +359,8 @@
 
 template <bool MLP>
 __device__ __forceinline__ void final_pass(const LAS float* X, int nrows, const bf16_t* Z, bf16_t* Y, const float* g, float factor, const bf16_t* U, const float* rowb) {
-    for (int idx = threadIdx.x; idx < nrows * 4; idx += 512) {
+    int t_ = threadIdx.x; asm volatile("" : "+v"(t_));
+    for (int idx = t_; idx < nrows * 4; idx += 512) {
         const int row = idx >> 2, seg = idx & 3;
         f32x4 x[8];
 #pragma unroll
@@ -377,20 +427,15 @@
 template <int MODE>
 __device__ __forceinline__ void attn_unit(LAS char* lds, const AttnArgs& a) {
     constexpr int ND0 = (MODE == 0) ? 4 : 8;
-    constexpr float SC = ModeC<MODE>::SC;
     int tid_ = threadIdx.x; asm volatile("" : "+v"(tid_));
     const int tid = tid_, wid = __builtin_amdgcn_readfirstlane(tid >> 6), lane = tid & 63, r32 = lane & 31, hi = lane >> 5;
     const int map = (MODE == 0) ? (wid >> 2) : 0, qg = (MODE == 0) ? (wid & 3) : wid;
     LAS char* V_lds = lds; LAS char* K_lds = lds + 2 * SHM_V;
     LAS float* wsf = (LAS float*)(lds + WSF_OFF) + wid * 64; LAS float* li_l = wsf; LAS float* al_l = wsf + 32;
-    LAS float* bias_l = (LAS float*)(lds + BIAS_OFF);
     float m_reg = -1e30f, l_reg = 0; f32x16 o[4] = {}; bf16x8 qr[ND0];
     const bf16_t* Qw = a.Q + (size_t)(qg * 32 + r32) * LDP + map * 64 + hi * 8;
 #pragma unroll
     for (int d0 = 0; d0 < ND0; ++d0) qr[d0] = ld8(Qw + d0 * 16);
-    const int nr = a.R0 + (wid >> 1), nqc = 32 * (wid & 1) + r32;
-    const int ncs = min(max(nqc - 8, 0), 48), nrs = min(max(nr - 4, 0), 56);
-    if (MODE == 1) { if (tid < 465) bias_l[tid] = a.rpb[tid] * (1.0f / SC); }
     const int sr = tid >> 4, sc = (tid & 15) * 8, vst0 = v_st(sr, sc), vst1 = v_st(32 + sr, sc);
     const int vb0 = (int)(uintptr_t)V_lds + v_rd_base(lane);
     const int n1 = a.n1, n2 = a.n2, NT = a.NT;
@@ -405,44 +450,38 @@
 #define SWAIT() asm volatile("s_waitcnt vmcnt(4)" ::: "memory")
 #define RESC(al) do { if (__any((al) < 1.f)) { if (hi == 0) al_l[r32] = (al); asm volatile("s_waitcnt lgkmcnt(0)" ::: "memory"); \
     _Pragma("unroll") for (int d = 0; d < 4; ++d) _Pragma("unroll") for (int r = 0; r < 16; ++r) o[d][r] *= al_l[crow(r, hi)]; } } while (0)
-#define ACT(j) ((MODE != 1) ? true : (((j) < n1) ? ((a.kfirst + (j)) >= nrs && (a.kfirst + (j)) <= nrs + 7) : ((j) < n1 + n2)))
-#define NAMASK(P0, P1, j) do { if (MODE == 1 && (j) < n1) { const int rel = (a.kfirst + (j)) - nr + 7; const LAS float* bl = bias_l + rel * 31 + 15 - nqc; \
-    _Pragma("unroll") for (int r = 0; r < 16; ++r) { const int kc0 = crow(r, hi), kc1 = 32 + kc0; \
-        const bool v0 = (unsigned)(kc0 - ncs) < 16u, v1 = (unsigned)(kc1 - ncs) < 16u; \
-        const float bb0 = bl[min(max(kc0, nqc - 15), nqc + 15)], bb1 = bl[min(max(kc1, nqc - 15), nqc + 15)]; \
-        P0[r] = v0 ? P0[r] + bb0 : -1e30f; P1[r] = v1 ? P1[r] + bb1 : -1e30f; } } } while (0)
-    f32x16 pA0, pA1, pB0, pB1; float mnA = 0.f, mnB = 0.f, alA = 1.f, alB = 1.f; bf16x8 pa0, pa1, pa2, pa3;
-    bool actA, actB;
+#define PIN(X) asm volatile("" : "+v"(X))
+#define PV_SM(VB, Q0, Q1, MNC, AL) do { \
+    pv_one<0>(o[0], (VB), pa0, pa1, pa2, pa3); sm_max<MODE>(Q0, Q1, m_reg, MNC, AL); PIN(MNC); PIN(AL); \
+    pv_one<1>(o[1], (VB), pa0, pa1, pa2, pa3); sm_scale<MODE>(Q0, MNC); sm_scale<MODE>(Q1, MNC); PIN(Q0); PIN(Q1); \
+    pv_one<2>(o[2], (VB), pa0, pa1, pa2, pa3); sm_exp(Q0); PIN(Q0); \
+    pv_one<3>(o[3], (VB), pa0, pa1, pa2, pa3); sm_exp(Q1); PIN(Q1); SBAR(); } while (0)
+    f32x16 pA0, pA1, pB0, pB1; float mcA, mcB, alA, alB; bf16x8 pa0, pa1, pa2, pa3;
     SLOAD(0, 0); asm volatile("s_waitcnt vmcnt(0)" ::: "memory"); SWRITE(0, 0); __syncthreads();
-    actA = ACT(0);
-    if (actA) { qkt<ND0>(pA0, pA1, K_lds, qr, r32, hi, map * 4); NAMASK(pA0, pA1, 0); partialSM<MODE>(pA0, pA1, m_reg, mnA, alA); } else { alA = 1.f; }
+    qkt<ND0>(pA0, pA1, K_lds, qr, r32, hi, map * 4);
+    sm_max<MODE>(pA0, pA1, m_reg, mcA, alA); sm_scale<MODE>(pA0, mcA); sm_scale<MODE>(pA1, mcA); sm_exp(pA0); sm_exp(pA1);
     SLOAD(1, 1); if (2 < NT) SLOAD(0, 2);
     SWAIT(); SWRITE(1, 1); __syncthreads();
     for (int j = 1; j + 1 < NT; j += 2) {
-        actB = ACT(j);
-        SBAR(); if (actB) { qkt<ND0>(pB0, pB1, K_lds + SHM_K, qr, r32, hi, map * 4); NAMASK(pB0, pB1, j); }
-        if (actA) finishSM(pA0, pA1, alA, l_reg, pa0, pa1, pa2, pa3); SBAR();
+        SBAR(); qkt<ND0>(pB0, pB1, K_lds + SHM_K, qr, r32, hi, map * 4);
+        sm_finish(pA0, pA1, alA, l_reg, pa0, pa1, pa2, pa3); SBAR();
         SLOAD(1, j + 2); SBAR();
-        if (actA) pv_d0(o, vb0, pa0, pa1, pa2, pa3);
-        if (actB) partialSM<MODE>(pB0, pB1, m_reg, mnB, alB); else alB = 1.f;
+        PV_SM(vb0, pB0, pB1, mcB, alB);
         __syncthreads(); SWAIT(); SWRITE(0, 0);
         RESC(alB); __syncthreads();
-        actA = ACT(j + 1);
-        SBAR(); if (actA) { qkt<ND0>(pA0, pA1, K_lds, qr, r32, hi, map * 4); NAMASK(pA0, pA1, j + 1); }
-        if (actB) finishSM(pB0, pB1, alB, l_reg, pa0, pa1, pa2, pa3); SBAR();
+        SBAR(); qkt<ND0>(pA0, pA1, K_lds, qr, r32, hi, map * 4);
+        sm_finish(pB0, pB1, alB, l_reg, pa0, pa1, pa2, pa3); SBAR();
         if (j + 3 < NT) SLOAD(0, j + 3); SBAR();
-        if (actB) pv_d0(o, vb0 + SHM_V, pa0, pa1, pa2, pa3);
-        if (actA) partialSM<MODE>(pA0, pA1, m_reg, mnA, alA); else alA = 1.f;
+        PV_SM(vb0 + SHM_V, pA0, pA1, mcA, alA);
         __syncthreads(); SWAIT(); SWRITE(1, 1);
         RESC(alA); __syncthreads();
     }
-    actB = ACT(NT - 1);
-    SBAR(); if (actB) { qkt<ND0>(pB0, pB1, K_lds + SHM_K, qr, r32, hi, map * 4); NAMASK(pB0, pB1, NT - 1); }
-    if (actA) finishSM(pA0, pA1, alA, l_reg, pa0, pa1, pa2, pa3); SBAR();
-    if (actA) pv_d0(o, vb0, pa0, pa1, pa2, pa3);
-    if (actB) partialSM<MODE>(pB0, pB1, m_reg, mnB, alB); else alB = 1.f;
-    __syncthreads(); RESC(alB);
-    if (actB) { finishSM(pB0, pB1, alB, l_reg, pa0, pa1, pa2, pa3); SBAR(); pv_d0(o, vb0 + SHM_V, pa0, pa1, pa2, pa3); }
+    SBAR(); qkt<ND0>(pB0, pB1, K_lds + SHM_K, qr, r32, hi, map * 4);
+    sm_finish(pA0, pA1, alA, l_reg, pa0, pa1, pa2, pa3); SBAR();
+    PV_SM(vb0, pB0, pB1, mcB, alB);
+    RESC(alB);
+    sm_finish(pB0, pB1, alB, l_reg, pa0, pa1, pa2, pa3); SBAR();
+    pv_d0(o, vb0 + SHM_V, pa0, pa1, pa2, pa3);
     asm volatile("s_waitcnt vmcnt(0)" ::: "memory");
     attn_epilogue<MODE>(lds, a, o, l_reg, li_l, map, qg, r32, hi);
 #undef TILE_PTRS
@@ -450,8 +489,8 @@
 #undef SWRITE
 #undef SWAIT
 #undef RESC
-#undef ACT
-#undef NAMASK
+#undef PV_SM
+#undef PIN
 }
 
 __device__ __forceinline__ void na_unit(LAS char* lds, const AttnArgs& a) {
@@ -639,50 +678,57 @@
     unsigned char* ws = p.ws;
     const float* mod = (const float*)(ws + WS_CTL + CTL_MOD);
     const float* rowss = (const float*)(ws + WS_CTL + CTL_ROWSS);
-    const float* Yf = (const float*)(ws + WS_P);
-    float* XC1 = (float*)(ws + WS_XC1);
+    const bf16_t* Y0 = (const bf16_t*)(ws + WS_Y0); const bf16_t* Y1 = (const bf16_t*)(ws + WS_P);
     bf16_t* H = (bf16_t*)(ws + WS_H);
-    const int nrows = (L == 0) ? MROWS : ((L == 1) ? MROWS : NLAT);
+    const int nrows = (L == 2) ? NLAT : MROWS;
     for (int row = gw; row < nrows; row += ngw) {
         const bool isctx = row >= NLAT; const int b = isctx ? 4 : (row >> 12);
-        const float* xin;
-        if (L == 0) xin = isctx ? p.ctx + (size_t)(row - NLAT) * DM : p.x + (size_t)row * DM;
-        else if (L == 1) xin = isctx ? p.ctx + (size_t)(row - NLAT) * DM : p.x + (size_t)row * DM;
-        else xin = p.out + (size_t)row * DM;
-        f32x4 v[8];
-#pragma unroll
-        for (int j = 0; j < 8; ++j) v[j] = *(const f32x4*)(xin + 4 * lane + 256 * j);
-        if (L >= 1) {
-            const int lp = L - 1;
-            const float rs = __builtin_amdgcn_rsqf(rowss[lp * MROWS + row] * (1.0f / DM) + EPS);
-            const float* gate = mod + ((size_t)(lp * 5 + b)) * 6144 + 4096;
-            const float* pg = p.post_g + lp * DM;
-            float* xo = (L == 2) ? p.out + (size_t)row * DM : (isctx ? XC1 + (size_t)(row - NLAT) * DM : p.out + (size_t)row * DM);
-#pragma unroll
-            for (int j = 0; j < 8; ++j) { const int cidx = 4 * lane + 256 * j;
-                const f32x4 y = *(const f32x4*)(Yf + (size_t)row * DM + cidx), gt = *(const f32x4*)(gate + cidx), g4 = *(const f32x4*)(pg + cidx);
-                v[j] = v[j] + gt * (y * rs) * g4;
-                *(f32x4*)(xo + cidx) = v[j]; }
+        const float* xin = isctx ? p.ctx + (size_t)(row - NLAT) * DM : p.x + (size_t)row * DM;
+        f32x4 v[4][2];
+#pragma unroll
+        for (int j = 0; j < 4; ++j) { v[j][0] = *(const f32x4*)(xin + 8 * lane + 512 * j); v[j][1] = *(const f32x4*)(xin + 8 * lane + 512 * j + 4); }
+#pragma unroll
+        for (int lp = 0; lp < 2; ++lp) {
+            if (lp < L) {
+                const float rs = __builtin_amdgcn_rsqf(rowss[lp * MROWS + row] * (1.0f / DM) + EPS);
+                const float* gate = mod + ((size_t)(lp * 5 + b)) * 6144 + 4096;
+                const float* pg = p.post_g + lp * DM;
+                const bf16_t* Yb = (lp == 0) ? Y0 : Y1;
+#pragma unroll
+                for (int j = 0; j < 4; ++j) { const int cidx = 8 * lane + 512 * j;
+                    const u32x4 w = *(const u32x4*)(Yb + (size_t)row * DM + cidx);
+                    const f32x4 g0 = *(const f32x4*)(gate + cidx), g1 = *(const f32x4*)(gate + cidx + 4), q0 = *(const f32x4*)(pg + cidx), q1 = *(const f32x4*)(pg + cidx + 4);
+                    const f32x4 y0 = {bf_lo(w.x), bf_hi(w.x), bf_lo(w.y), bf_hi(w.y)}, y1 = {bf_lo(w.z), bf_hi(w.z), bf_lo(w.w), bf_hi(w.w)};
+                    v[j][0] = v[j][0] + g0 * (y0 * rs) * q0; v[j][1] = v[j][1] + g1 * (y1 * rs) * q1; }
+            }
         }
-        if (L <= 1) {
+        if (L == 2) {
+            float* xo = p.out + (size_t)row * DM;
+#pragma unroll
+            for (int j = 0; j < 4; ++j) { *(f32x4*)(xo + 8 * lane + 512 * j) = v[j][0]; *(f32x4*)(xo + 8 * lane + 512 * j + 4) = v[j][1]; }
+        } else {
             float ss = 0.f;
 #pragma unroll
-            for (int j = 0; j < 8; ++j) ss += (v[j][0] * v[j][0] + v[j][1] * v[j][1]) + (v[j][2] * v[j][2] + v[j][3] * v[j][3]);
+            for (int j = 0; j < 4; ++j)
+#pragma unroll
+                for (int e = 0; e < 2; ++e) ss += (v[j][e][0] * v[j][e][0] + v[j][e][1] * v[j][e][1]) + (v[j][e][2] * v[j][e][2] + v[j][e][3] * v[j][e][3]);
             ss = wave_sum(ss);
             const float rstd = __builtin_amdgcn_rsqf(ss * (1.0f / DM) + EPS);
             const float* shift = mod + ((size_t)(L * 5 + b)) * 6144; const float* scale = shift + 2048; const float* pg = p.pre_g + L * DM;
 #pragma unroll
-            for (int j = 0; j < 8; ++j) { const int cidx = 4 * lane + 256 * j;
-                const f32x4 sh = *(const f32x4*)(shift + cidx), scv = *(const f32x4*)(scale + cidx), g4 = *(const f32x4*)(pg + cidx);
-                const f32x4 hv = (v[j] * rstd) * g4 * (scv + 1.0f) + sh;
-                u32x2 w; w.x = cvt_pk_bf16(hv[0], hv[1]); w.y = cvt_pk_bf16(hv[2], hv[3]);
-                *(u32x2*)(H + (size_t)row * DM + cidx) = w; }
+            for (int j = 0; j < 4; ++j) { const int cidx = 8 * lane + 512 * j;
+                f32x4 hv[2];
+#pragma unroll
+                for (int e = 0; e < 2; ++e) { const f32x4 sh = *(const f32x4*)(shift + cidx + 4 * e), scv = *(const f32x4*)(scale + cidx + 4 * e), g4 = *(const f32x4*)(pg + cidx + 4 * e);
+                    hv[e] = (v[j][e] * rstd) * g4 * (scv + 1.0f) + sh; }
+                u32x4 w; w.x = cvt_pk_bf16(hv[0][0], hv[0][1]); w.y = cvt_pk_bf16(hv[0][2], hv[0][3]); w.z = cvt_pk_bf16(hv[1][0], hv[1][1]); w.w = cvt_pk_bf16(hv[1][2], hv[1][3]);
+                *(u32x4*)(H + (size_t)row * DM + cidx) = w; }
         }
     }
 }
 
 template <int L>
-__device__ __forceinline__ void mixer_phase(const Params& p, LAS unsigned char* lds8, int tid) {
+__device__ __forceinline__ void mixer_phase(const Params& p, LAS unsigned char* lds8, int tid, int qslot, int umask) {
     LAS char* lds = (LAS char*)lds8;
     unsigned char* ws = p.ws;
     const bf16_t* P = (const bf16_t*)(ws + WS_P);
@@ -690,14 +736,14 @@
     const float* tab = (const float*)(ws + WS_TAB);
     const float lam = tab[2048 + L];
     const float lam_init = (L == 0) ? 0.2f : 0.35550906759096926f;
-    unsigned* qctr = (unsigned*)(ws + WS_CTL + CTL_QCTR) + 64 * L;
+    unsigned* qctr = (unsigned*)(ws + WS_CTL + CTL_QCTR) + 64 * qslot;
     volatile LAS unsigned* misc = (volatile LAS unsigned*)(lds8 + MISC_OFF);
     constexpr int N_DIFF = NB * 6 * 32, N_NA = NB * 6 * 16, N_DIFFC = (L == 0) ? NB * 6 * 2 : 0, N_SMC = (L == 0) ? NB * 6 : 0, N_MLP = NB * 32 * 4, N_MLPC = (L == 0) ? NB * 2 * 4 : 0;
     constexpr int NU = N_DIFF + N_NA + N_DIFFC + N_SMC + N_MLP + N_MLPC;
 #define PULL() do { if (tid == 0) misc[0] = atomicAdd(qctr, 1u); __syncthreads(); u = (int)misc[0]; __syncthreads(); } while (0)
     int u; PULL();
     constexpr int E_DIFF = N_DIFF, E_NA = E_DIFF + N_NA, E_DIFFC = E_NA + N_DIFFC, E_SMC = E_DIFFC + N_SMC;
-    while ((UNIT_MASK & 1) && u < E_DIFF) {
+    while (u < E_DIFF) { if (!(umask & 1)) { PULL(); continue; }
         const int qb = u & 31, h = (u >> 5) % 6, b = u / 192;
         att::AttnArgs a{};
         const size_t t0 = (size_t)b * SEQ, tq = t0 + qb * 128, tc = (size_t)NLAT + b * CTXL;
@@ -709,7 +755,7 @@
         att::attn_unit<0>(lds, a);
         PULL();
     }
-    while ((UNIT_MASK & 2) && u >= E_DIFF && u < E_NA) {
+    while (u >= E_DIFF && u < E_NA) { if (!(umask & 2)) { PULL(); continue; }
         const int v = u - E_DIFF; const int g4 = v & 15, h = (v >> 4) % 6, b = v / 96;
         att::AttnArgs a{};
         const int R0 = 4 * g4, kfirst = min(max(R0 - 4, 0), 56), klast = min(max(R0 - 1, 0), 56) + 7, nloc = klast - kfirst + 1;
@@ -723,7 +769,7 @@
         att::na_unit(lds, a);
         PULL();
     }
-    while ((UNIT_MASK & 4) && L == 0 && u >= E_NA && u < E_DIFFC) {
+    while (L == 0 && u >= E_NA && u < E_DIFFC) { if (!(umask & 4)) { PULL(); continue; }
         const int v = u - E_NA; const int qb = v & 1, h = (v >> 1) % 6, b = v / 12;
         att::AttnArgs a{};
         const size_t tc = (size_t)NLAT + b * CTXL, tq = tc + qb * 128;
@@ -734,7 +780,7 @@
         att::attn_unit<0>(lds, a);
         PULL();
     }
-    while ((UNIT_MASK & 8) && L == 0 && u >= E_DIFFC && u < E_SMC) {
+    while (L == 0 && u >= E_DIFFC && u < E_SMC) { if (!(umask & 8)) { PULL(); continue; }
         const int v = u - E_DIFFC; const int h = v % 6, b = v / 6;
         att::AttnArgs a{};
         const size_t tc = (size_t)NLAT + b * CTXL;
@@ -745,7 +791,7 @@
         att::attn_unit<2>(lds, a);
         PULL();
     }
-    while ((UNIT_MASK & 16) && u >= E_SMC && u < NU) {
+    while (u >= E_SMC && u < NU) { if (!(umask & 16)) { PULL(); continue; }
         const int v = u - E_SMC;
         att::MlpArgs m{};
         size_t t0;
@@ -823,7 +869,6 @@
 __global__ void __launch_bounds__(512, 2) mega_fwd(Params p) {
     extern __shared__ __attribute__((aligned(16))) unsigned char lds_raw[];
     LAS unsigned char* lds = (LAS unsigned char*)lds_raw;
-    cg::grid_group grid = cg::this_grid();
     const int tid = threadIdx.x, lane = tid & 63, wave = __builtin_amdgcn_readfirstlane(tid >> 6);
     unsigned char* ws = p.ws;
     const int lo = p.ph_lo, hi = p.ph_hi;
@@ -835,28 +880,32 @@
 #define PH_MASK 0x3ff
 #endif
 #define IN(k) (((PH_MASK >> (k)) & 1) && lo <= (k) && (k) < hi)
-#define SEAM(k) do { if (IN(k) && IN((k) + 1)) { if ((k) == 0) grid.sync(); else xcd_barrier(bar); } } while (0)
+#define SEAM(k) do { if (IN(k) && IN((k) + 1)) { xcd_barrier(bar); } } while (0)
     if (IN(0)) phase0(p, lds, tid, lane, wave);
     SEAM(0);
     if (IN(1)) norm_phase<0>(p, lane, wave);
     SEAM(1);
-    if (IN(2)) { pg8::Gemm g{(const bf16_t*)(ws + WS_H), (const bf16_t*)(ws + WS_WIN), DM}; pg8::Sched S; S.init(68, 30, gridDim.x, blockIdx.x, 0);
+    if (IN(2)) for (int rep = 0; rep < ((DUP_PHASE == 2) ? 2 : 1); ++rep) { if (rep) xcd_barrier(bar); pg8::Gemm g{(const bf16_t*)(ws + WS_H), (const bf16_t*)(ws + WS_WIN), DM}; pg8::Sched S; S.init(68, 30, gridDim.x, blockIdx.x, 0);
         pg8::Epi1 E{(bf16_t*)(ws + WS_P), (const float*)(ws + WS_TAB), (const float*)(ws + WS_TAB) + 1024}; pg8::gemm_phase<pg8::Epi1>(lds, g, S, E); }
     SEAM(2);
-    if (IN(3)) mixer_phase<0>(p, lds, tid);
+    if (IN(3)) mixer_phase<0>(p, lds, tid, 0, UNIT_MASK);
     SEAM(3);
     if (IN(4)) { pg8::Gemm g{(const bf16_t*)(ws + WS_H), (const bf16_t*)(ws + WS_WOUT), DM}; pg8::Sched S; S.init(68, 8, gridDim.x, blockIdx.x, 0);
-        pg8::Epi2 E{(float*)(ws + WS_P), (float*)(ws + WS_CTL + CTL_ROWSS)}; pg8::gemm_phase<pg8::Epi2>(lds, g, S, E); }
+        pg8::Epi2 E{(bf16_t*)(ws + WS_Y0), (float*)(ws + WS_CTL + CTL_ROWSS)}; pg8::gemm_phase<pg8::Epi2>(lds, g, S, E); }
     SEAM(4);
     if (IN(5)) norm_phase<1>(p, lane, wave);
+    if (DUP_PHASE == 5) { xcd_barrier(bar); norm_phase<1>(p, lane, wave); }
     SEAM(5);
     if (IN(6)) { pg8::Gemm g{(const bf16_t*)(ws + WS_H), (const bf16_t*)(ws + WS_WIN) + (size_t)INW * DM, DM}; pg8::Sched S; S.init(64, 30, gridDim.x, blockIdx.x, 48);
         pg8::Epi1 E{(bf16_t*)(ws + WS_P), (const float*)(ws + WS_TAB), (const float*)(ws + WS_TAB) + 1024}; pg8::gemm_phase<pg8::Epi1>(lds, g, S, E); }
     SEAM(6);
-    if (IN(7)) mixer_phase<1>(p, lds, tid);
+    if (IN(7)) mixer_phase<1>(p, lds, tid, 1, UNIT_MASK);
+    if (DUP_PHASE == 7) { xcd_barrier(bar); mixer_phase<1>(p, lds, tid, 2, DUP_UMASK); }
     SEAM(7);
     if (IN(8)) { pg8::Gemm g{(const bf16_t*)(ws + WS_H), (const bf16_t*)(ws + WS_WOUT) + (size_t)DM * DM, DM}; pg8::Sched S; S.init(64, 8, gridDim.x, blockIdx.x, 0);
-        pg8::Epi2 E{(float*)(ws + WS_P), (float*)(ws + WS_CTL + CTL_ROWSS) + MROWS}; pg8::gemm_phase<pg8::Epi2>(lds, g, S, E); }
+        pg8::Epi2 E{(bf16_t*)(ws + WS_P), (float*)(ws + WS_CTL + CTL_ROWSS) + MROWS}; pg8::gemm_phase<pg8::Epi2>(lds, g, S, E); }
+    if (DUP_PHASE == 8) { xcd_barrier(bar); pg8::Gemm g{(const bf16_t*)(ws + WS_H), (const bf16_t*)(ws + WS_WOUT) + (size_t)DM * DM, DM}; pg8::Sched S; S.init(64, 8, gridDim.x, blockIdx.x, 0);
+        pg8::Epi2 E{(bf16_t*)(ws + WS_P), (float*)(ws + WS_CTL + 786432)}; pg8::gemm_phase<pg8::Epi2>(lds, g, S, E); }
     SEAM(8);
     if (IN(9)) norm_phase<2>(p, lane, wave);
 #undef IN
```
